# Kernel tuning notes

Hardware: AMD Instinct MI355X
Metric: run time of the kernel (lower is better)

## Reference

```python
"""One inference step of a 1-layer hybrid decoder trunk (Hymba-style parallel head groups).

Layer (post-norm, DeepNorm residual scaling, macaron channel mixing):
  x <- LN1(ALPHA*x + 0.5*SwiGLU_1(x))
  x <- LN2(ALPHA*x + W_out [ RG-LRU group (x) || DSA sparse-attention group (x) ])
  x <- LN3(ALPHA*x + 0.5*SwiGLU_2(x))
One combined input projection w_in whose columns are partitioned as
  [rnn_x | rnn_gate | q | k | v | q_idx | k_idx | w_idx]; one output projection w_out.

Inputs:
  x_prompt (BATCH, SEQ, D_MODEL), x_sample (DEC_BATCH, DEC_SEQ, D_MODEL)
  cache_k, cache_v   (DEPTH, N_POOL, PAGE_SIZE, N_KV_HEADS, HEAD_DIM)  paged attention K/V
  cache_k_idx        (DEPTH, N_POOL, PAGE_SIZE, IDX_DIM)               paged indexer keys
  state_conv         (DEPTH, DEC_BATCH, CONV_W-1, D_RNN)                last conv input rows
  state_rnn          (DEPTH, DEC_BATCH, D_RNN)                          RG-LRU hidden state
  page_table         (DEC_BATCH, N_PAGES) int32, N_PAGES = PAST_LEN // PAGE_SIZE
  then per-layer weights (leading DEPTH axis).
Output tuple:
  (y_prompt (BATCH, SEQ, D_MODEL), y_sample (DEC_BATCH, DEC_SEQ, D_MODEL),
   k_prompt (DEPTH, BATCH, SEQ, N_KV_HEADS, HEAD_DIM), v_prompt (same),
   k_idx_prompt (DEPTH, BATCH, SEQ, IDX_DIM), conv_prompt (DEPTH, BATCH, CONV_W-1, D_RNN),
   rnn_prompt (DEPTH, BATCH, D_RNN),
   k_sample (DEPTH, DEC_BATCH, DEC_SEQ, N_KV_HEADS, HEAD_DIM), v_sample (same),
   k_idx_sample (DEPTH, DEC_BATCH, DEC_SEQ, IDX_DIM), conv_sample (DEPTH, DEC_BATCH, CONV_W-1, D_RNN),
   rnn_sample (DEPTH, DEC_BATCH, D_RNN))
"""
import functools
import jax, jax.numpy as jnp
from jax import lax
import numpy as np

D_MODEL = 2048
BATCH = 2
SEQ = 4096
DEPTH = 1
DEC_BATCH = 32
DEC_SEQ = 4
PAST_LEN = 8192
PAGE_SIZE = 128

D_MIX = D_MODEL
D_RNN = D_MIX // 2
LRU_BLOCKS = 8
LRU_BW = D_RNN // LRU_BLOCKS
CONV_W = 4
LRU_C = 8.0
HEAD_DIM = 128
N_Q_HEADS = (D_MIX - D_RNN) // HEAD_DIM
N_KV_HEADS = 4
GQA_GROUP = N_Q_HEADS // N_KV_HEADS
IDX_HEADS = 8
IDX_DIM = 64
TOPK_MAX = 256
Q_BLOCK = 128
D_FF = 5504
LN_EPS = 1e-5
ALPHA = (2.0 * DEPTH) ** 0.25
BETA = (8.0 * DEPTH) ** -0.25
ATTN_SCALE = HEAD_DIM ** -0.5
IDX_SCALE = IDX_DIM ** -0.5
IDX_W_SCALE = IDX_HEADS ** -0.5
SPLIT_SIZES = (D_RNN, D_RNN, N_Q_HEADS * HEAD_DIM, N_KV_HEADS * HEAD_DIM,
               N_KV_HEADS * HEAD_DIM, IDX_HEADS * IDX_DIM, IDX_DIM, IDX_HEADS)
D_IN = sum(SPLIT_SIZES)
SPLIT_POINTS = tuple(int(s) for s in np.cumsum(SPLIT_SIZES)[:-1])


def layer_norm(x, g, b):
    xf = x.astype(jnp.float32)
    mu = jnp.mean(xf, axis=-1, keepdims=True)
    var = jnp.mean(jnp.square(xf - mu), axis=-1, keepdims=True)
    return ((xf - mu) * lax.rsqrt(var + LN_EPS) * g + b).astype(x.dtype)


def swiglu(x, w_gu, w_down):
    gate, up = jnp.split(x @ w_gu, 2, axis=-1)
    return (jax.nn.silu(gate) * up) @ w_down


def causal_conv(x, buf, w, b):
    T = x.shape[1]
    xp = jnp.concatenate([buf.astype(x.dtype), x], axis=1)
    out = b + w[0] * xp[:, 0:T]
    for j in range(1, CONV_W):
        out = out + w[j] * xp[:, j:j + T]
    return out, xp[:, -(CONV_W - 1):]


def rg_lru(xc, h0, w_a, b_a, w_i, b_i, lam):
    B, T, _ = xc.shape
    xb = xc.reshape(B, T, LRU_BLOCKS, LRU_BW)
    r = jax.nn.sigmoid((jnp.einsum('btnc,ncd->btnd', xb, w_a).reshape(B, T, D_RNN) + b_a).astype(jnp.float32))
    i = jax.nn.sigmoid((jnp.einsum('btnc,ncd->btnd', xb, w_i).reshape(B, T, D_RNN) + b_i).astype(jnp.float32))
    log_a = -LRU_C * r * jax.nn.softplus(-lam.astype(jnp.float32))
    a = jnp.exp(log_a)
    u = jnp.sqrt(-jnp.expm1(2.0 * log_a)) * i * xc.astype(jnp.float32)
    u = u.at[:, 0].add(a[:, 0] * h0.astype(jnp.float32))

    def combine(left, right):
        return (left[0] * right[0], right[0] * left[1] + right[1])

    _, h = lax.associative_scan(combine, (a, u), axis=1)
    return h, h[:, -1]


def indexer_scores(qi, wi, ki):
    s = jax.nn.relu(jnp.einsum('bqhd,bld->bqhl', qi, ki).astype(jnp.float32) * IDX_SCALE)
    return jnp.einsum('bqhl,bqh->bql', s, wi.astype(jnp.float32) * IDX_W_SCALE)


def attend_selected(q, kg, vg, valid):
    B, Q = q.shape[:2]
    qg = q.reshape(B, Q, N_KV_HEADS, GQA_GROUP, HEAD_DIM)
    logits = jnp.einsum('bqngd,bqsnd->bqngs', qg, kg).astype(jnp.float32) * ATTN_SCALE
    logits = jnp.where(valid[:, :, None, None, :], logits, -jnp.inf)
    p = jax.nn.softmax(logits, axis=-1).astype(vg.dtype)
    o = jnp.einsum('bqngs,bqsnd->bqngd', p, vg)
    return o.reshape(B, Q, N_Q_HEADS * HEAD_DIM)


def select_and_attend(q, scores, admissible, t_pos, topk, gather):
    scores = jnp.where(admissible[None], scores, -jnp.inf)
    _, idx = lax.top_k(scores, topk)
    valid = idx <= t_pos[None, :, None]
    kg, vg = gather(idx)
    return attend_selected(q, kg, vg, valid)


def prompt_sparse_attention(q, k, v, qi, ki, wi):
    B, S = q.shape[:2]
    topk = min(TOPK_MAX, S // 4)
    n_blk = S // Q_BLOCK
    key_pos = jnp.arange(S)

    def to_blocks(a):
        return jnp.moveaxis(a.reshape((B, n_blk, Q_BLOCK) + a.shape[2:]), 1, 0)

    def gather(idx):
        take = jax.vmap(lambda rows, ii: rows[ii])
        return take(k, idx), take(v, idx)

    def one_block(args):
        qb, qib, wib, blk = args
        t = blk * Q_BLOCK + jnp.arange(Q_BLOCK)
        scores = indexer_scores(qib, wib, ki)
        admissible = key_pos[None, :] <= t[:, None]
        return select_and_attend(qb, scores, admissible, t, topk, gather)

    out = lax.map(one_block, (to_blocks(q), to_blocks(qi), to_blocks(wi), jnp.arange(n_blk)))
    return jnp.moveaxis(out, 0, 1).reshape(B, S, N_Q_HEADS * HEAD_DIM)


def sample_sparse_attention(q, k, v, qi, ki, wi, cache_k, cache_v, cache_k_idx, page_table):
    B, T = q.shape[:2]
    n_past = page_table.shape[1] * PAGE_SIZE
    L = n_past + T
    topk = min(TOPK_MAX, L // 4)
    past_ki = cache_k_idx[page_table].reshape(B, n_past, IDX_DIM)
    keys_idx = jnp.concatenate([past_ki, ki.astype(past_ki.dtype)], axis=1)
    t = n_past + jnp.arange(T)
    scores = indexer_scores(qi, wi, keys_idx)
    admissible = jnp.arange(L)[None, :] <= t[:, None]

    def gather(idx):
        in_past = idx < n_past
        pidx = jnp.minimum(idx, n_past - 1)
        phys = jax.vmap(lambda pt, ii: pt[ii])(page_table, pidx // PAGE_SIZE)
        off = pidx % PAGE_SIZE
        nidx = jnp.clip(idx - n_past, 0, T - 1)
        take = jax.vmap(lambda rows, ii: rows[ii])

        def pick(pool, new):
            past_rows = pool[phys, off]
            new_rows = take(new, nidx).astype(past_rows.dtype)
            return jnp.where(in_past[..., None, None], past_rows, new_rows)

        return pick(cache_k, k), pick(cache_v, v)

    return select_and_attend(q, scores, admissible, t, topk, gather)


def decoder_layer(x, attn_fn, conv_buf, h0, ln1_g, ln1_b, ffn1_w_gu, ffn1_w_down, w_in,
                  conv_w, conv_b, lru_w_a, lru_b_a, lru_w_i, lru_b_i, lru_lambda, w_out,
                  ln2_g, ln2_b, ffn2_w_gu, ffn2_w_down, ln3_g, ln3_b):
    B, T, _ = x.shape
    x = layer_norm(ALPHA * x + 0.5 * swiglu(x, ffn1_w_gu, ffn1_w_down), ln1_g, ln1_b)
    xr, gr, q, k, v, qi, ki, wi = jnp.split(x @ w_in, SPLIT_POINTS, axis=-1)
    xc, conv_state = causal_conv(xr, conv_buf, conv_w, conv_b)
    h, h_last = rg_lru(xc, h0, lru_w_a, lru_b_a, lru_w_i, lru_b_i, lru_lambda)
    rnn_out = h.astype(x.dtype) * jax.nn.gelu(gr)
    q = q.reshape(B, T, N_Q_HEADS, HEAD_DIM)
    k = k.reshape(B, T, N_KV_HEADS, HEAD_DIM)
    v = v.reshape(B, T, N_KV_HEADS, HEAD_DIM)
    qi = qi.reshape(B, T, IDX_HEADS, IDX_DIM)
    attn_out = attn_fn(q, k, v, qi, ki, wi)
    mix = jnp.concatenate([rnn_out, attn_out.astype(x.dtype)], axis=-1) @ w_out
    x = layer_norm(ALPHA * x + mix, ln2_g, ln2_b)
    x = layer_norm(ALPHA * x + 0.5 * swiglu(x, ffn2_w_gu, ffn2_w_down), ln3_g, ln3_b)
    return x, k, v, ki, conv_state, h_last


def setup_inputs(seed: int = 0) -> dict:
    key = jax.random.key(seed)
    ks = jax.random.split(key, 32)
    n_pages = PAST_LEN // PAGE_SIZE
    n_used = DEC_BATCH * n_pages
    n_pool = n_used + n_used // 4

    def nrm(k, shape, scale):
        return jax.random.normal(k, shape, jnp.float32) * scale

    u = jax.random.uniform(ks[19], (DEPTH, D_RNN), jnp.float32, minval=0.9, maxval=0.999)
    s = u ** (1.0 / LRU_C)
    return {
        'x_prompt': nrm(ks[0], (BATCH, SEQ, D_MODEL), 1.0),
        'x_sample': nrm(ks[1], (DEC_BATCH, DEC_SEQ, D_MODEL), 1.0),
        'cache_k': nrm(ks[2], (DEPTH, n_pool, PAGE_SIZE, N_KV_HEADS, HEAD_DIM), 1.0),
        'cache_v': nrm(ks[3], (DEPTH, n_pool, PAGE_SIZE, N_KV_HEADS, HEAD_DIM), 1.0),
        'cache_k_idx': nrm(ks[4], (DEPTH, n_pool, PAGE_SIZE, IDX_DIM), 1.0),
        'state_conv': nrm(ks[5], (DEPTH, DEC_BATCH, CONV_W - 1, D_RNN), 1.0),
        'state_rnn': nrm(ks[6], (DEPTH, DEC_BATCH, D_RNN), 0.5),
        'page_table': jax.random.permutation(ks[7], n_pool)[:n_used].reshape(DEC_BATCH, n_pages).astype(jnp.int32),
        'ln1_g': 1.0 + nrm(ks[8], (DEPTH, D_MODEL), 0.01),
        'ln1_b': nrm(ks[9], (DEPTH, D_MODEL), 0.01),
        'ffn1_w_gu': nrm(ks[10], (DEPTH, D_MODEL, 2 * D_FF), D_MODEL ** -0.5),
        'ffn1_w_down': nrm(ks[11], (DEPTH, D_FF, D_MODEL), BETA * D_FF ** -0.5),
        'w_in': nrm(ks[12], (DEPTH, D_MODEL, D_IN), D_MODEL ** -0.5),
        'conv_w': nrm(ks[13], (DEPTH, CONV_W, D_RNN), CONV_W ** -0.5),
        'conv_b': nrm(ks[14], (DEPTH, D_RNN), 0.01),
        'lru_w_a': nrm(ks[15], (DEPTH, LRU_BLOCKS, LRU_BW, LRU_BW), LRU_BW ** -0.5),
        'lru_b_a': nrm(ks[16], (DEPTH, D_RNN), 0.01),
        'lru_w_i': nrm(ks[17], (DEPTH, LRU_BLOCKS, LRU_BW, LRU_BW), LRU_BW ** -0.5),
        'lru_b_i': nrm(ks[18], (DEPTH, D_RNN), 0.01),
        'lru_lambda': jnp.log(s) - jnp.log1p(-s),
        'w_out': nrm(ks[20], (DEPTH, D_MIX, D_MODEL), BETA * D_MIX ** -0.5),
        'ln2_g': 1.0 + nrm(ks[21], (DEPTH, D_MODEL), 0.01),
        'ln2_b': nrm(ks[22], (DEPTH, D_MODEL), 0.01),
        'ffn2_w_gu': nrm(ks[23], (DEPTH, D_MODEL, 2 * D_FF), D_MODEL ** -0.5),
        'ffn2_w_down': nrm(ks[24], (DEPTH, D_FF, D_MODEL), BETA * D_FF ** -0.5),
        'ln3_g': 1.0 + nrm(ks[25], (DEPTH, D_MODEL), 0.01),
        'ln3_b': nrm(ks[26], (DEPTH, D_MODEL), 0.01),
    }


def reference(x_prompt, x_sample, cache_k, cache_v, cache_k_idx, state_conv, state_rnn, page_table,
              ln1_g, ln1_b, ffn1_w_gu, ffn1_w_down, w_in, conv_w, conv_b, lru_w_a, lru_b_a,
              lru_w_i, lru_b_i, lru_lambda, w_out, ln2_g, ln2_b, ffn2_w_gu, ffn2_w_down, ln3_g, ln3_b):
    B = x_prompt.shape[0]
    y_p, y_s = x_prompt, x_sample
    kp_l, vp_l, kip_l, cp_l, hp_l = [], [], [], [], []
    ks_l, vs_l, kis_l, cs_l, hs_l = [], [], [], [], []
    for l in range(DEPTH):
        lw = dict(ln1_g=ln1_g[l], ln1_b=ln1_b[l], ffn1_w_gu=ffn1_w_gu[l], ffn1_w_down=ffn1_w_down[l],
                  w_in=w_in[l], conv_w=conv_w[l], conv_b=conv_b[l], lru_w_a=lru_w_a[l],
                  lru_b_a=lru_b_a[l], lru_w_i=lru_w_i[l], lru_b_i=lru_b_i[l],
                  lru_lambda=lru_lambda[l], w_out=w_out[l], ln2_g=ln2_g[l], ln2_b=ln2_b[l],
                  ffn2_w_gu=ffn2_w_gu[l], ffn2_w_down=ffn2_w_down[l], ln3_g=ln3_g[l], ln3_b=ln3_b[l])
        y_p, kp, vp, kip, cp, hp = decoder_layer(
            y_p, prompt_sparse_attention,
            jnp.zeros((B, CONV_W - 1, D_RNN), y_p.dtype), jnp.zeros((B, D_RNN), jnp.float32), **lw)
        sample_attn = functools.partial(sample_sparse_attention, cache_k=cache_k[l], cache_v=cache_v[l],
                                        cache_k_idx=cache_k_idx[l], page_table=page_table)
        y_s, ksm, vsm, kism, csm, hsm = decoder_layer(y_s, sample_attn, state_conv[l], state_rnn[l], **lw)
        kp_l.append(kp); vp_l.append(vp); kip_l.append(kip); cp_l.append(cp); hp_l.append(hp)
        ks_l.append(ksm); vs_l.append(vsm); kis_l.append(kism); cs_l.append(csm); hs_l.append(hsm)
    return (y_p, y_s,
            jnp.stack(kp_l), jnp.stack(vp_l), jnp.stack(kip_l), jnp.stack(cp_l), jnp.stack(hp_l),
            jnp.stack(ks_l), jnp.stack(vs_l), jnp.stack(kis_l), jnp.stack(cs_l), jnp.stack(hs_l))
```

## Files before the change

kernel.hip:

```cpp
#include <hip/hip_runtime.h>
#include <stdint.h>

namespace pg8 {
#define PG8_LAS __attribute__((address_space(3)))
typedef unsigned short bf16_t;
typedef short bf16x8 __attribute__((ext_vector_type(8)));
typedef float f32x4 __attribute__((ext_vector_type(4)));
typedef unsigned u32x4 __attribute__((ext_vector_type(4)));
constexpr int BM = 256, BK = 64, HALF = 128, HTB = HALF * BK * 2  , STAGE_BYTES = 8 * HTB, NXCD = 8, WGM = 8;

__host__ __device__ __forceinline__ int lds_byte(int r, int c) { const int st = (r >> 4) * 2 + (c >> 5), rr = r & 15, cc = c & 31, ob = rr * 64 + cc * 2; return st * 1024 + (ob ^ (((ob >> 9) & 1) << 5)); }
__host__ __device__ __forceinline__ void stage_rc(int b, int& R, int& C) { const int st = b / 1024, sb = b % 1024, swz = sb ^ (((sb >> 9) & 1) << 5); R = (st >> 1) * 16 + swz / 64; C = (st & 1) * 32 + (swz % 64) / 2; }
__host__ __device__ __forceinline__ int perm32(int rho) { const int n = rho >> 4, i = rho & 15; return 8 * (i >> 2) + 4 * n + (i & 3); }

struct Unit { int pm, pn; };
struct Gemm { const bf16_t* A; const bf16_t* Bt; int M, N, K; };

struct StaticOrder {
    int nM, nN, nwg, G, c;
    __host__ __device__ void init(int M, int N, int G_, int c_) { nM = M / BM; nN = N / BM; nwg = nM * nN; G = G_; c = c_; }
    __host__ __device__ bool next(int i, Unit& u) const {
        const long L = (long)i * G + c; if (L >= nwg) return false;
        int wgid = (int)L; { const int q = nwg / NXCD, r = nwg % NXCD, xcd = wgid % NXCD, off = wgid / NXCD; wgid = (xcd < r ? xcd * (q + 1) : r * (q + 1) + (xcd - r) * q) + off; }
        const int nig = WGM * nN, gid = wgid / nig, fm = gid * WGM, gsz = (nM - fm) < WGM ? (nM - fm) : WGM;
        u.pm = fm + ((wgid % nig) % gsz); u.pn = (wgid % nig) / gsz; return true;
    }
    __device__ __forceinline__ void a_ready(const Unit&) const {}
    __device__ __forceinline__ void done(const Unit&) const {}
};

__device__ __forceinline__ unsigned cvt_pk_bf16(float lo, float hi) { unsigned r; asm volatile("v_cvt_pk_bf16_f32 %0, %1, %2" : "=v"(r) : "v"(lo), "v"(hi)); return r; }
typedef float f32x2 __attribute__((ext_vector_type(2)));

template <class Epi, class Sched, bool ALIGN_EPI = false, bool SP2 = false>
__device__ __forceinline__ void gemm_phase(PG8_LAS unsigned char* lds, const Gemm g, const Sched& S, const Epi& E) {
    const int tid = threadIdx.x, wid = __builtin_amdgcn_readfirstlane(tid >> 6), lane = tid & 63, wr = wid >> 2, wc = wid & 3, fr = lane & 15, fq = lane >> 4;
    const int K = g.K, nt = K / BK;
    unsigned voffA[2], voffB[2];
#pragma unroll
    for (int i = 0; i < 2; ++i) { int R, C; stage_rc(tid * 16 + i * 8192, R, C); const int Rb = Epi::PERM ? ((R & ~31) + perm32(R & 31)) : R;
        voffA[i] = (unsigned)(R * K + C) * 2u; voffB[i] = (unsigned)(Rb * K + C) * 2u; }
    const size_t kstep = (size_t)(BK * 2);
    const size_t hstep = (size_t)HALF * K * 2;
    const size_t tstep = 2 * hstep;
    const unsigned ldsw = (unsigned)wid * 1024u;
    const int aoff = lds_byte(wr * 64 + fr, fq * 8), boff = lds_byte(wc * 32 + fr, fq * 8);
#define PG8_SA(b, h) (((b) * 2 + (h)) * HTB)
#define PG8_SB(b, h) ((4 + (b) * 2 + (h)) * HTB)
#define PG8_STAGE(bufoff, gbase, voff) do { _Pragma("unroll") for (int _i = 0; _i < 2; ++_i) \
        __builtin_amdgcn_global_load_lds((const unsigned*)((const char*)(gbase) + (voff)[_i]), (PG8_LAS unsigned*)(lds + (bufoff) + ldsw + _i * 8192), 16, 0, 0); } while (0)
#define PG8_LDA(dst, b, h) do { _Pragma("unroll") for (int m = 0; m < 4; ++m) _Pragma("unroll") for (int k = 0; k < 2; ++k) dst[m][k] = *(const PG8_LAS bf16x8*)(lds + PG8_SA(b, h) + aoff + m * 2048 + k * 1024); } while (0)
#define PG8_LDB(dst, b, h) do { _Pragma("unroll") for (int n = 0; n < 2; ++n) _Pragma("unroll") for (int k = 0; k < 2; ++k) dst[n][k] = *(const PG8_LAS bf16x8*)(lds + PG8_SB(b, h) + boff + n * 2048 + k * 1024); } while (0)
#define PG8_MMA(ai, bj, At, Bt) do { __builtin_amdgcn_s_setprio(1); _Pragma("unroll") for (int m = 0; m < 4; ++m) _Pragma("unroll") for (int n = 0; n < 2; ++n) _Pragma("unroll") for (int k = 0; k < 2; ++k) \
        acc[ai][bj][m][n] = __builtin_amdgcn_mfma_f32_16x16x32_bf16(Bt[n][k], At[m][k], acc[ai][bj][m][n], 0, 0, 0); __builtin_amdgcn_s_setprio(0); } while (0)
#define PG8_WAIT_V(n) asm volatile("s_waitcnt vmcnt(" #n ")" ::: "memory")
#define PG8_WAIT_L(n) asm volatile("s_waitcnt lgkmcnt(" #n ")" ::: "memory")
#define PG8_BAR __builtin_amdgcn_s_barrier()
#define PG8_SCHED __builtin_amdgcn_sched_barrier(0)
    Unit cur, nxt; int ui = 0;
    if (!S.next(0, cur)) return;
    f32x4 acc[2][2][4][2];
#pragma unroll
    for (int a = 0; a < 2; ++a)
#pragma unroll
        for (int b = 0; b < 2; ++b)
#pragma unroll
            for (int m = 0; m < 4; ++m)
#pragma unroll
                for (int n = 0; n < 2; ++n) acc[a][b][m][n] = (f32x4){0.f, 0.f, 0.f, 0.f};
    bf16x8 At[4][2], B0[2][2], B1[2][2];
    const char* cA = (const char*)g.A + (size_t)cur.pm * tstep; const char* cB = (const char*)g.Bt + (size_t)cur.pn * tstep;
    S.a_ready(cur);
    if constexpr (SP2) {
        PG8_STAGE(PG8_SB(0, 0), cB, voffB); PG8_STAGE(PG8_SB(0, 1), cB + hstep, voffB); PG8_STAGE(PG8_SA(0, 0), cA, voffA); PG8_STAGE(PG8_SA(0, 1), cA + hstep, voffA);
        if (wr == 1) PG8_BAR;
        PG8_WAIT_V(2); PG8_BAR;
        PG8_STAGE(PG8_SB(1, 0), cB + kstep, voffB); PG8_STAGE(PG8_SA(1, 0), cA + kstep, voffA); PG8_STAGE(PG8_SB(1, 1), cB + hstep + kstep, voffB);
        PG8_WAIT_V(6); PG8_BAR;
    } else {
        PG8_STAGE(PG8_SB(0, 0), cB, voffB); PG8_STAGE(PG8_SA(0, 0), cA, voffA); PG8_STAGE(PG8_SB(0, 1), cB + hstep, voffB); PG8_STAGE(PG8_SA(0, 1), cA + hstep, voffA);
        if (wr == 1) PG8_BAR;
        PG8_WAIT_V(4); PG8_BAR;
        PG8_STAGE(PG8_SB(1, 0), cB + kstep, voffB); PG8_STAGE(PG8_SA(1, 0), cA + kstep, voffA); PG8_STAGE(PG8_SB(1, 1), cB + hstep + kstep, voffB);
        PG8_WAIT_V(6); PG8_BAR;
    }
    for (;;) {
        const bool has_next = S.next(ui + 1, nxt);
        const char* nA = has_next ? (const char*)g.A + (size_t)nxt.pm * tstep : cA; const char* nB = has_next ? (const char*)g.Bt + (size_t)nxt.pn * tstep : cB;
        for (int t = 0; t < nt; t += 2) {
            const bool last = (t == nt - 2);
            const char* a1 = cA + (size_t)(t + 1) * kstep;
            const char* a2 = last ? nA : cA + (size_t)(t + 2) * kstep; const char* b2 = last ? nB : cB + (size_t)(t + 2) * kstep;
            const char* a3 = a2 + kstep; const char* b3 = b2 + kstep;
            if (last && has_next) S.a_ready(nxt);
            if constexpr (SP2) {
            PG8_LDB(B0, 0, 0); PG8_LDB(B1, 0, 1); PG8_SCHED; PG8_LDA(At, 0, 0); PG8_STAGE(PG8_SA(1, 1), a1 + hstep, voffA);
            PG8_WAIT_V(8); PG8_WAIT_L(0); PG8_BAR; PG8_MMA(0, 0, At, B0); PG8_MMA(0, 1, At, B1); PG8_BAR; PG8_SCHED;
            PG8_LDA(At, 0, 1); PG8_STAGE(PG8_SB(0, 0), b2, voffB); PG8_STAGE(PG8_SB(0, 1), b2 + hstep, voffB); PG8_STAGE(PG8_SA(0, 0), a2, voffA);
            PG8_WAIT_V(8); PG8_WAIT_L(0); PG8_BAR; PG8_MMA(1, 0, At, B0); PG8_MMA(1, 1, At, B1); PG8_BAR; PG8_SCHED;
            PG8_LDB(B0, 1, 0); PG8_LDB(B1, 1, 1); PG8_SCHED; PG8_LDA(At, 1, 0); PG8_STAGE(PG8_SA(0, 1), a2 + hstep, voffA);
            PG8_WAIT_V(8); PG8_WAIT_L(0); PG8_BAR; PG8_MMA(0, 0, At, B0); PG8_MMA(0, 1, At, B1); PG8_BAR; PG8_SCHED;
            PG8_LDA(At, 1, 1); PG8_STAGE(PG8_SB(1, 0), b3, voffB); PG8_STAGE(PG8_SB(1, 1), b3 + hstep, voffB); PG8_STAGE(PG8_SA(1, 0), a3, voffA);
            PG8_WAIT_V(8); PG8_WAIT_L(0); PG8_BAR; PG8_MMA(1, 0, At, B0); PG8_MMA(1, 1, At, B1); PG8_BAR; PG8_SCHED;
            } else {
            PG8_LDB(B0, 0, 0); PG8_SCHED; PG8_LDA(At, 0, 0); PG8_STAGE(PG8_SA(1, 1), a1 + hstep, voffA);
            PG8_WAIT_L(8); PG8_BAR; PG8_WAIT_L(0); PG8_MMA(0, 0, At, B0); PG8_BAR; PG8_SCHED;
            PG8_LDB(B1, 0, 1); PG8_STAGE(PG8_SB(0, 0), b2, voffB);
            PG8_BAR; PG8_WAIT_L(0); PG8_MMA(0, 1, At, B1); PG8_BAR;
            PG8_LDA(At, 0, 1); PG8_STAGE(PG8_SA(0, 0), a2, voffA);
            PG8_BAR; PG8_WAIT_L(0); PG8_MMA(1, 0, At, B0); PG8_BAR; PG8_SCHED;
            PG8_STAGE(PG8_SB(0, 1), b2 + hstep, voffB);
            PG8_WAIT_V(6); PG8_BAR; PG8_MMA(1, 1, At, B1); PG8_BAR;
            PG8_LDB(B0, 1, 0); PG8_SCHED; PG8_LDA(At, 1, 0); PG8_STAGE(PG8_SA(0, 1), a2 + hstep, voffA);
            PG8_WAIT_L(8); PG8_BAR; PG8_WAIT_L(0); PG8_MMA(0, 0, At, B0); PG8_BAR; PG8_SCHED;
            PG8_LDB(B1, 1, 1); PG8_STAGE(PG8_SB(1, 0), b3, voffB);
            PG8_BAR; PG8_WAIT_L(0); PG8_MMA(0, 1, At, B1); PG8_BAR;
            PG8_LDA(At, 1, 1); PG8_STAGE(PG8_SA(1, 0), a3, voffA);
            PG8_BAR; PG8_WAIT_L(0); PG8_MMA(1, 0, At, B0); PG8_BAR; PG8_SCHED;
            PG8_STAGE(PG8_SB(1, 1), b3 + hstep, voffB);
            PG8_WAIT_V(6); PG8_BAR; PG8_MMA(1, 1, At, B1); PG8_BAR;
            }
        }
        if constexpr (ALIGN_EPI) { if (wr == 0) PG8_BAR; }
        if constexpr (!Epi::AFTER_DRAIN) { E(acc, cur, wr, wc, fr, fq); S.done(cur); }
        if (!has_next) break;
#pragma unroll
        for (int a = 0; a < 2; ++a)
#pragma unroll
            for (int b = 0; b < 2; ++b)
#pragma unroll
                for (int m = 0; m < 4; ++m)
#pragma unroll
                    for (int n = 0; n < 2; ++n) acc[a][b][m][n] = (f32x4){0.f, 0.f, 0.f, 0.f};
        cur = nxt; cA = nA; cB = nB; ++ui;
        if constexpr (ALIGN_EPI) { if (wr == 1) PG8_BAR; }
    }
    PG8_WAIT_V(0);
    if constexpr (!ALIGN_EPI) { if (wr == 0) PG8_BAR; }
    PG8_BAR;
    if constexpr (Epi::AFTER_DRAIN) { E.fused(acc, cur, wr, wc, fr, fq, lds, wid, lane); S.done(cur); }
#undef PG8_SA
#undef PG8_SB
#undef PG8_STAGE
#undef PG8_LDA
#undef PG8_LDB
#undef PG8_MMA
#undef PG8_WAIT_V
#undef PG8_WAIT_L
#undef PG8_BAR
#undef PG8_SCHED
}

}

#define XB_TMO      128
#define XB_XCNT(j)  (256  + 64 * (j))
#define XB_XSUB(j)  (1280 + 64 * (j))
#define XB_XGEN(j)  (2304 + 64 * (j))
#define XB_TOP      3328
#define XB_TOPGEN   3392
#define XCD_BAR_WORDS 3456
#define XB_SPIN_CAP (1u << 18)
#define LAS __attribute__((address_space(3)))

__device__ __forceinline__ unsigned xb_ld(unsigned* p)              { return __hip_atomic_load(p, __ATOMIC_RELAXED, __HIP_MEMORY_SCOPE_AGENT); }
__device__ __forceinline__ unsigned xb_add(unsigned* p, unsigned v) { return __hip_atomic_fetch_add(p, v, __ATOMIC_RELAXED, __HIP_MEMORY_SCOPE_AGENT); }
__device__ __forceinline__ unsigned xb_xcc_id() { return (unsigned)__builtin_amdgcn_s_getreg((3 << 11) | 20) & 0xFu; }
#define XB_SPIN(cond, bar) do { unsigned _sp = 0; while (cond) { __builtin_amdgcn_s_sleep(1); \
    if ((++_sp & 255u) == 0u) { if (xb_ld(&(bar)[XB_TMO])) break; if (_sp > XB_SPIN_CAP) { atomicAdd(&(bar)[XB_TMO], 1u); break; } } } } while (0)

struct XcdBarrier {
    unsigned* bar; unsigned x;
    volatile LAS unsigned* st;
};

__device__ __forceinline__ XcdBarrier xcd_barrier_post(unsigned* bar, volatile LAS unsigned* st) {
    XcdBarrier b; b.bar = bar; b.x = xb_xcc_id(); b.st = st;
    if (threadIdx.x == 0) (void)xb_add(&bar[XB_XCNT(b.x)], 1u);
    return b;
}
__device__ __forceinline__ void xcd_barrier_complete(unsigned* bar, unsigned x, unsigned& nloc, unsigned& nx) {
    const unsigned G = gridDim.x * gridDim.y * gridDim.z;
    unsigned sum, cnt, mine, sp = 0u;
    for (;;) {
        sum = 0u; cnt = 0u; mine = 0u;
#pragma unroll
        for (unsigned j = 0; j < 16; ++j) { const unsigned c = xb_ld(&bar[XB_XCNT(j)]); sum += c; cnt += (c > 0u) ? 1u : 0u; mine = (j == x) ? c : mine; }
        if (sum == G) break;
        __builtin_amdgcn_s_sleep(1);
        if ((++sp & 255u) == 0u) { if (xb_ld(&bar[XB_TMO])) break; if (sp > XB_SPIN_CAP) { atomicAdd(&bar[XB_TMO], 1u); break; } }
    }
    nloc = mine > 0u ? mine : 1u; nx = cnt > 0u ? cnt : 1u;
}

__device__ __forceinline__ void xcd_barrier(const XcdBarrier& b) {
    asm volatile("s_waitcnt vmcnt(0)" ::: "memory");
    __syncthreads();
    if (threadIdx.x == 0) {
        unsigned* bar = b.bar;
        __builtin_amdgcn_s_waitcnt(0);
        unsigned nloc = b.st[0], nx = b.st[1];
        if (nloc == 0u) { xcd_barrier_complete(bar, b.x, nloc, nx); b.st[0] = nloc; b.st[1] = nx; }
        const unsigned old = xb_add(&bar[XB_XSUB(b.x)], 1u);
        const unsigned gen = old / nloc;
        if (old + 1u == (gen + 1u) * nloc) {
            __builtin_amdgcn_fence(__ATOMIC_RELEASE, "agent");
            asm volatile("s_waitcnt vmcnt(0)" ::: "memory");
            const unsigned og = xb_add(&bar[XB_TOP], 1u);
            const unsigned tg = og / nx;
            if (og + 1u == (tg + 1u) * nx) xb_add(&bar[XB_TOPGEN], 1u);
            else XB_SPIN(xb_ld(&bar[XB_TOPGEN]) == tg, bar);
            __builtin_amdgcn_fence(__ATOMIC_ACQUIRE, "agent");
            xb_add(&bar[XB_XGEN(b.x)], 1u);
            asm volatile("s_waitcnt vmcnt(0)" ::: "memory");
        } else {
            XB_SPIN(xb_ld(&bar[XB_XGEN(b.x)]) == gen, bar);
            __builtin_amdgcn_fence(__ATOMIC_ACQUIRE, "agent");
            asm volatile("s_waitcnt vmcnt(0)" ::: "memory");
        }
    }
    __syncthreads();
}


namespace {
typedef unsigned short bf16_t;
typedef float f32x4 __attribute__((ext_vector_type(4)));
typedef unsigned u32x4 __attribute__((ext_vector_type(4)));
typedef unsigned u32x2 __attribute__((ext_vector_type(2)));

constexpr int D = 2048, SEQ = 4096, NB = 2, MP = NB * SEQ, DB = 32, DS = 4, MS = DB * DS, MT = MP + MS, MPAD = 8448;
constexpr int DFF = 5504, DRNN = 1024, HD = 128, NKV = 4, IDH = 8, IDD = 64, DIN = 4680, DINP = 4864;
constexpr int NPAGES = 64, PAGE = 128, NPAST = NPAGES * PAGE, LS = NPAST + DS, TOPK = 256;
constexpr int C_XR = 0, C_GR = 1024, C_Q = 2048, C_K = 3072, C_V = 3584, C_QI = 4096, C_KI = 4608, C_WI = 4672;
constexpr float ALPHA = 1.189207115002721f, LN_EPS = 1e-5f, ATTN_SCALE = 0.08838834764831845f, IDX_SCALE = 0.125f, IDX_W_SCALE = 0.35355339059327373f;
constexpr size_t O_YP = 0, O_YS = 16777216, O_KP = 17039360, O_VP = 21233664, O_KIP = 25427968, O_CP = 25952256, O_HP = 25958400,
                 O_KS = 25960448, O_VS = 26025984, O_KIS = 26091520, O_CS = 26099712, O_HS = 26198016;
constexpr int SCS_LD = 8256;
constexpr int ZLD = DINP;

constexpr size_t al256(size_t x) { return (x + 255) & ~(size_t)255; }
constexpr size_t WS_CTL = 0;
constexpr size_t CTL_BYTES = 65536;
constexpr size_t WS_WGU1 = WS_CTL + CTL_BYTES;
constexpr size_t WS_WD1 = WS_WGU1 + al256((size_t)2 * DFF * D * 2);
constexpr size_t WS_WIN = WS_WD1 + al256((size_t)D * DFF * 2);
constexpr size_t WS_WOUT = WS_WIN + al256((size_t)DINP * D * 2);
constexpr size_t WS_WGU2 = WS_WOUT + al256((size_t)D * D * 2);
constexpr size_t WS_WD2 = WS_WGU2 + al256((size_t)2 * DFF * D * 2);
constexpr size_t WS_XB = WS_WD2 + al256((size_t)D * DFF * 2);
constexpr size_t WS_H = WS_XB + al256((size_t)MPAD * D * 2);
constexpr size_t WS_T = WS_H + al256((size_t)MPAD * DFF * 2);
constexpr size_t WS_X1 = WS_T + al256((size_t)MPAD * D * 4);
constexpr size_t WS_X2 = WS_X1 + al256((size_t)MPAD * D * 4);
constexpr size_t WS_Z = WS_X2 + al256((size_t)MPAD * D * 4);
constexpr size_t WS_CATB = WS_Z + al256((size_t)MPAD * DINP * 4);
constexpr size_t WS_HL = WS_CATB + al256((size_t)MPAD * D * 2);
constexpr size_t WS_PP = WS_HL + al256((size_t)MT * DRNN * 4);
constexpr size_t WS_GI = WS_PP + al256((size_t)MT * DRNN * 4);
constexpr size_t WS_SCP = WS_GI + al256((size_t)MT * DRNN * 4);
constexpr size_t WS_SCS = WS_SCP + al256((size_t)MP * SEQ * 4);
constexpr size_t WS_SEL = WS_SCS + al256((size_t)MS * SCS_LD * 4);
constexpr size_t WS_NSEL = WS_SEL + al256((size_t)MT * TOPK * 4);
constexpr size_t WS_SUMA = WS_NSEL + al256((size_t)MT * 4);
constexpr size_t WS_SUMH = WS_SUMA + al256((size_t)130 * DRNN * 4);
constexpr size_t WS_WAT = WS_SUMH + al256((size_t)130 * DRNN * 4);
constexpr size_t WS_WIT = WS_WAT + al256((size_t)8 * 128 * 128 * 2);
constexpr size_t WS_BM = WS_WIT + al256((size_t)8 * 128 * 128 * 2);
constexpr size_t WS_QB = WS_BM + al256((size_t)MP * 64 * 8);
constexpr size_t WS_KB = WS_QB + al256((size_t)MP * 1024 * 2);
constexpr size_t WS_VB = WS_KB + al256((size_t)MP * 512 * 2);
constexpr size_t WS_END = WS_VB + al256((size_t)MP * 512 * 2);
constexpr size_t WS_CTR = WS_CTL + 32768;

constexpr int NWAVES = 8, NTHREADS = 512;
#ifndef REP_G
#define REP_G 1
#endif
#ifndef REP_T
#define REP_T 1
#endif
#ifndef REP_5
#define REP_5 2
#endif
constexpr int LDS_STAGE = 131072, LDS_MISC = 134144, LDS_BYTES = 135168;

struct Params {
    const float* in[27];
    float* out;
    unsigned char* ws;
    int ph_lo, ph_hi, li, pad_;
};

__device__ __forceinline__ unsigned cvt_pk_bf16(float lo, float hi) { unsigned r; asm volatile("v_cvt_pk_bf16_f32 %0, %1, %2" : "=v"(r) : "v"(lo), "v"(hi)); return r; }
__device__ __forceinline__ float sigmoidf_(float x) { return 1.0f / (1.0f + expf(-x)); }
__device__ __forceinline__ float gelu_tanh(float x) { return 0.5f * x * (1.0f + tanhf(0.7978845608028654f * (x + 0.044715f * x * x * x))); }
__device__ __forceinline__ bf16_t f2bf(float f) { return (bf16_t)(cvt_pk_bf16(f, 0.f) & 0xffffu); }

struct EpiSwiGLU {
    static constexpr bool PERM = true, AFTER_DRAIN = false;
    bf16_t* H;
    __device__ __forceinline__ void operator()(const f32x4 (&acc)[2][2][4][2], const pg8::Unit& u, int wr, int wc, int fr, int fq) const {
        const int row0 = u.pm * 256 + wr * 64 + fr, col0 = u.pn * 128 + wc * 32 + 8 * fq;
#pragma unroll
        for (int ai = 0; ai < 2; ++ai)
#pragma unroll
            for (int m = 0; m < 4; ++m) {
                bf16_t* rowp = H + (size_t)(row0 + ai * 128 + m * 16) * DFF + col0;
                float h[8];
#pragma unroll
                for (int n = 0; n < 2; ++n)
#pragma unroll
                    for (int j = 0; j < 4; ++j) {
                        const float g = acc[ai][0][m][n][j], up = acc[ai][1][m][n][j];
                        const float sg = __builtin_amdgcn_rcpf(1.0f + __builtin_amdgcn_exp2f(-1.4426950408889634f * g));
                        h[n * 4 + j] = g * sg * up;
                    }
                u32x4 w; w.x = cvt_pk_bf16(h[0], h[1]); w.y = cvt_pk_bf16(h[2], h[3]); w.z = cvt_pk_bf16(h[4], h[5]); w.w = cvt_pk_bf16(h[6], h[7]);
                *(u32x4*)rowp = w;
            }
    }
};
struct EpiResid {
    static constexpr bool PERM = false, AFTER_DRAIN = false;
    const float* Xp; const float* Xs; float* T; float s;
    __device__ __forceinline__ void operator()(const f32x4 (&acc)[2][2][4][2], const pg8::Unit& u, int wr, int wc, int fr, int fq) const {
        const int row0 = u.pm * 256 + wr * 64 + fr, col0 = u.pn * 256 + wc * 32 + 4 * fq;
#pragma unroll
        for (int ai = 0; ai < 2; ++ai)
#pragma unroll
            for (int m = 0; m < 4; ++m) {
                const int row = row0 + ai * 128 + m * 16;
                if (row < MT) {
                    const float* xr = (row < MP) ? Xp + (size_t)row * D + col0 : Xs + (size_t)(row - MP) * D + col0;
                    float* tr = T + (size_t)row * D + col0;
#pragma unroll
                    for (int bj = 0; bj < 2; ++bj)
#pragma unroll
                        for (int n = 0; n < 2; ++n) { const f32x4 xv = *(const f32x4*)(xr + bj * 128 + n * 16); *(f32x4*)(tr + bj * 128 + n * 16) = xv * ALPHA + acc[ai][bj][m][n] * s; }
                }
            }
    }
};
struct EpiF32 {
    static constexpr bool PERM = false, AFTER_DRAIN = false;
    float* C; int ldc;
    __device__ __forceinline__ void operator()(const f32x4 (&acc)[2][2][4][2], const pg8::Unit& u, int wr, int wc, int fr, int fq) const {
        const int row0 = u.pm * 256 + wr * 64 + fr, col0 = u.pn * 256 + wc * 32 + 4 * fq;
#pragma unroll
        for (int ai = 0; ai < 2; ++ai)
#pragma unroll
            for (int m = 0; m < 4; ++m) {
                float* rowp = C + (size_t)(row0 + ai * 128 + m * 16) * ldc + col0;
#pragma unroll
                for (int bj = 0; bj < 2; ++bj)
#pragma unroll
                    for (int n = 0; n < 2; ++n) *(f32x4*)(rowp + bj * 128 + n * 16) = acc[ai][bj][m][n];
            }
    }
};

template <int MODE>
__device__ __forceinline__ void transpose_cvt(const float* __restrict__ W, int K, int N, int Npad, bf16_t* __restrict__ Wt, PG8_LAS float* tile) {
    const int tid = threadIdx.x, ntn = Npad / 64, ntk = K / 64, ntiles = ntn * ntk;
    for (int t = blockIdx.x; t < ntiles; t += gridDim.x) {
        const int tn = t % ntn, tk = t / ntn, n0 = tn * 64, k0 = tk * 64;
        int s0;
        if (MODE == 1) { const int tile256 = n0 >> 8, j = n0 & 255; s0 = (j < 128) ? tile256 * 128 + j : DFF + tile256 * 128 + (j - 128); } else s0 = n0;
#pragma unroll
        for (int i = 0; i < 8; ++i) {
            const int e = tid + 512 * i, k = e >> 6, n = e & 63;
            tile[k * 65 + n] = (MODE == 1 || s0 + n < N) ? W[(size_t)(k0 + k) * N + s0 + n] : 0.f;
        }
        __syncthreads();
        {
            const int n = tid >> 3, kq = (tid & 7) * 8;
            float v[8];
#pragma unroll
            for (int j = 0; j < 8; ++j) v[j] = tile[(kq + j) * 65 + n];
            u32x4 w; w.x = cvt_pk_bf16(v[0], v[1]); w.y = cvt_pk_bf16(v[2], v[3]); w.z = cvt_pk_bf16(v[4], v[5]); w.w = cvt_pk_bf16(v[6], v[7]);
            *(u32x4*)(Wt + (size_t)(n0 + n) * K + k0 + kq) = w;
        }
        __syncthreads();
    }
}
__device__ __forceinline__ void cvt_x(const float* __restrict__ xp, const float* __restrict__ xs, bf16_t* __restrict__ XB) {
    const size_t n4 = (size_t)MPAD * D / 4;
    for (size_t i = (size_t)blockIdx.x * NTHREADS + threadIdx.x; i < n4; i += (size_t)gridDim.x * NTHREADS) {
        const size_t e = i * 4, row = e / D;
        f32x4 v = (f32x4){0.f, 0.f, 0.f, 0.f};
        if (row < (size_t)MP) v = *(const f32x4*)(xp + e); else if (row < (size_t)MT) v = *(const f32x4*)(xs + (e - (size_t)MP * D));
        u32x2 w; w.x = cvt_pk_bf16(v[0], v[1]); w.y = cvt_pk_bf16(v[2], v[3]);
        *(u32x2*)(XB + e) = w;
    }
}
__device__ __forceinline__ void ln_phase(const float* __restrict__ T, const float* __restrict__ g, const float* __restrict__ b, float* __restrict__ Xo, bf16_t* __restrict__ Xb) {
    const int lane = threadIdx.x & 63, wave = threadIdx.x >> 6;
    f32x4 gv[8], bv[8];
#pragma unroll
    for (int i = 0; i < 8; ++i) { gv[i] = *(const f32x4*)(g + lane * 4 + 256 * i); bv[i] = *(const f32x4*)(b + lane * 4 + 256 * i); }
    for (int row = blockIdx.x * NWAVES + wave; row < MT; row += gridDim.x * NWAVES) {
        const float* tr = T + (size_t)row * D + lane * 4;
        f32x4 v[8]; float s = 0.f;
#pragma unroll
        for (int i = 0; i < 8; ++i) { v[i] = *(const f32x4*)(tr + 256 * i); s += (v[i][0] + v[i][1]) + (v[i][2] + v[i][3]); }
#pragma unroll
        for (int o = 32; o >= 1; o >>= 1) s += __shfl_xor(s, o);
        const float mean = s * (1.0f / D);
        float q = 0.f;
#pragma unroll
        for (int i = 0; i < 8; ++i) { const f32x4 d = v[i] - mean; q += (d[0] * d[0] + d[1] * d[1]) + (d[2] * d[2] + d[3] * d[3]); }
#pragma unroll
        for (int o = 32; o >= 1; o >>= 1) q += __shfl_xor(q, o);
        const float rstd = rsqrtf(q * (1.0f / D) + LN_EPS);
#pragma unroll
        for (int i = 0; i < 8; ++i) {
            const f32x4 o = (v[i] - mean) * rstd * gv[i] + bv[i];
            if (Xo) *(f32x4*)(Xo + (size_t)row * D + lane * 4 + 256 * i) = o;
            if (Xb) { u32x2 w; w.x = cvt_pk_bf16(o[0], o[1]); w.y = cvt_pk_bf16(o[2], o[3]); *(u32x2*)(Xb + (size_t)row * D + lane * 4 + 256 * i) = w; }
        }
    }
}


typedef short bf16x8 __attribute__((ext_vector_type(8)));
typedef float f32x16 __attribute__((ext_vector_type(16)));
__device__ __forceinline__ int crow(int reg, int h) { return (reg & 3) + 8 * (reg >> 2) + 4 * h; }
constexpr int LRU_CH = 64, LRU_NCHUNK = MT / LRU_CH  , LRU_PCHUNK = MP / LRU_CH  , LRU_CPB = SEQ / LRU_CH  ;
constexpr int L_XCF = 0, L_XCB = 32768, L_AA = 50176, L_UU = 82944, XCB_PITCH = 272;
__device__ __forceinline__ void lru_local_unit(const Params& p, PG8_LAS unsigned char* lds, int u) {
    const int tid = threadIdx.x, lane = tid & 63, wave = tid >> 6;
    unsigned char* ws = p.ws;
    const float* Z = (const float*)(ws + WS_Z);
    const float* state_conv = p.in[5]; const float* state_rnn = p.in[6];
    const float* cw = p.in[13]; const float* cb = p.in[14];
    const float* ba = p.in[16]; const float* bi = p.in[18]; const float* lam = p.in[19];
    const bf16_t* WAt = (const bf16_t*)(ws + WS_WAT); const bf16_t* WIt = (const bf16_t*)(ws + WS_WIT);
    float* HL = (float*)(ws + WS_HL); float* PP = (float*)(ws + WS_PP); float* SUMA = (float*)(ws + WS_SUMA); float* SUMH = (float*)(ws + WS_SUMH);
    float* out = p.out;
    PG8_LAS float* XCF = (PG8_LAS float*)(lds + L_XCF); PG8_LAS float* AA = (PG8_LAS float*)(lds + L_AA); PG8_LAS float* UU = (PG8_LAS float*)(lds + L_UU);
    {
        const int ck = u >> 3, nb = u & 7;
        {
            const int c = tid & 127, rg = tid >> 7, ch = nb * 128 + c;
            const float w0 = cw[ch], w1 = cw[DRNN + ch], w2 = cw[2 * DRNN + ch], w3 = cw[3 * DRNN + ch], cbv = cb[ch];
            if (ck < LRU_PCHUNK) {
                const int b = ck / LRU_CPB, t0 = (ck % LRU_CPB) * LRU_CH + rg * 16;
                const float* zc = Z + (size_t)(b * SEQ) * ZLD + C_XR + ch;
                float x0 = (t0 - 3 >= 0) ? zc[(size_t)(t0 - 3) * ZLD] : 0.f, x1 = (t0 - 2 >= 0) ? zc[(size_t)(t0 - 2) * ZLD] : 0.f, x2 = (t0 - 1 >= 0) ? zc[(size_t)(t0 - 1) * ZLD] : 0.f;
#pragma unroll
                for (int i = 0; i < 16; ++i) {
                    const int t = t0 + i, lr = rg * 16 + i;
                    const float x3 = zc[(size_t)t * ZLD];
                    const float xc = cbv + w0 * x0 + w1 * x1 + w2 * x2 + w3 * x3;
                    XCF[lr * 128 + c] = xc;
                    *(PG8_LAS bf16_t*)(lds + L_XCB + lr * XCB_PITCH + c * 2) = f2bf(xc);
                    if (t >= SEQ - 3) out[O_CP + (size_t)(b * 3 + (t - (SEQ - 3))) * DRNN + ch] = x3;
                    x0 = x1; x1 = x2; x2 = x3;
                }
            } else {
#pragma unroll
                for (int i = 0; i < 16; ++i) {
                    const int lr = rg * 16 + i, rs = (ck - LRU_PCHUNK) * LRU_CH + lr, bs = rs >> 2, tt = rs & 3;
                    float xv[4];
#pragma unroll
                    for (int j = 0; j < 4; ++j) { const int pp = tt + j; xv[j] = (pp < 3) ? state_conv[(size_t)(bs * 3 + pp) * DRNN + ch] : Z[(size_t)(MP + bs * DS + pp - 3) * ZLD + C_XR + ch]; }
                    const float xc = cbv + w0 * xv[0] + w1 * xv[1] + w2 * xv[2] + w3 * xv[3];
                    XCF[lr * 128 + c] = xc;
                    *(PG8_LAS bf16_t*)(lds + L_XCB + lr * XCB_PITCH + c * 2) = f2bf(xc);
                    if (tt >= 1) out[O_CS + (size_t)(bs * 3 + (tt - 1)) * DRNN + ch] = xv[3];
                }
            }
        }
        __syncthreads();
        {
            const int mt = wave >> 2, nt = wave & 3, r = lane & 31, kh = lane >> 5;
            f32x16 acc_a, acc_i;
#pragma unroll
            for (int i = 0; i < 16; ++i) { acc_a[i] = 0.f; acc_i[i] = 0.f; }
            const bf16_t* wa = WAt + (size_t)nb * 16384 + (size_t)(nt * 32 + r) * 128 + kh * 8;
            const bf16_t* wi = WIt + (size_t)nb * 16384 + (size_t)(nt * 32 + r) * 128 + kh * 8;
#pragma unroll
            for (int ks = 0; ks < 8; ++ks) {
                const bf16x8 af = *(const PG8_LAS bf16x8*)(lds + L_XCB + (mt * 32 + r) * XCB_PITCH + (ks * 16 + kh * 8) * 2);
                const bf16x8 bfa = *(const bf16x8*)(wa + ks * 16);
                const bf16x8 bfi = *(const bf16x8*)(wi + ks * 16);
                acc_a = __builtin_amdgcn_mfma_f32_32x32x16_bf16(af, bfa, acc_a, 0, 0, 0);
                acc_i = __builtin_amdgcn_mfma_f32_32x32x16_bf16(af, bfi, acc_i, 0, 0, 0);
            }
            const int col = nt * 32 + r, ch = nb * 128 + col, hh = lane >> 5;
            const float l = lam[ch], sp = (-l > 20.f) ? -l : log1pf(expf(-l)), bac = ba[ch], bic = bi[ch];
#pragma unroll
            for (int i = 0; i < 16; ++i) {
                const int lr = mt * 32 + crow(i, hh);
                const float xc = XCF[lr * 128 + col];
                const float rg = sigmoidf_(acc_a[i] + bac), ig = sigmoidf_(acc_i[i] + bic);
                const float log_a = -8.0f * rg * sp;
                AA[lr * 128 + col] = expf(log_a);
                UU[lr * 128 + col] = sqrtf(-expm1f(2.0f * log_a)) * ig * xc;
            }
        }
        __syncthreads();
        if (tid < 128) {
            const int c = tid, ch = nb * 128 + c;
            if (ck < LRU_PCHUNK) {
                float h = 0.f, P = 1.f;
#pragma unroll 8
                for (int lr = 0; lr < LRU_CH; ++lr) {
                    const float a = AA[lr * 128 + c], uu = UU[lr * 128 + c];
                    h = a * h + uu; P *= a;
                    const size_t g = (size_t)(ck * LRU_CH + lr) * DRNN + ch;
                    HL[g] = h; PP[g] = P;
                }
                SUMA[(size_t)ck * DRNN + ch] = P; SUMH[(size_t)ck * DRNN + ch] = h;
            } else {
                float h = 0.f;
#pragma unroll 8
                for (int lr = 0; lr < LRU_CH; ++lr) {
                    const int rs = (ck - LRU_PCHUNK) * LRU_CH + lr, bs = rs >> 2, tt = rs & 3;
                    if (tt == 0) h = state_rnn[(size_t)bs * DRNN + ch];
                    const float a = AA[lr * 128 + c], uu = UU[lr * 128 + c];
                    h = a * h + uu;
                    const size_t g = (size_t)(ck * LRU_CH + lr) * DRNN + ch;
                    HL[g] = h; PP[g] = 0.f;
                    if (tt == 3) out[O_HS + (size_t)bs * DRNN + ch] = h;
                }
                SUMA[(size_t)ck * DRNN + ch] = 0.f; SUMH[(size_t)ck * DRNN + ch] = 0.f;
            }
        }
        __syncthreads();
    }
}
__device__ __forceinline__ void lru_fixup_unit(const Params& p, int ck) {
    const int tid = threadIdx.x, ch = tid * 2;
    unsigned char* ws = p.ws;
    const float* Z = (const float*)(ws + WS_Z);
    const float* HL = (const float*)(ws + WS_HL); const float* PP = (const float*)(ws + WS_PP); const float* SUMA = (const float*)(ws + WS_SUMA); const float* SUMH = (const float*)(ws + WS_SUMH);
    bf16_t* CATB = (bf16_t*)(ws + WS_CATB);
    typedef float f32x2 __attribute__((ext_vector_type(2)));
    f32x2 carry = (f32x2){0.f, 0.f};
    const bool prompt = ck < LRU_PCHUNK;
    if (prompt) {
        const int b = ck / LRU_CPB, kk = ck % LRU_CPB;
#pragma unroll 4
        for (int j = 0; j < kk; ++j) {
            const f32x2 A = *(const f32x2*)(SUMA + (size_t)(b * LRU_CPB + j) * DRNN + ch), Hh = *(const f32x2*)(SUMH + (size_t)(b * LRU_CPB + j) * DRNN + ch);
            carry = A * carry + Hh;
        }
    }
#pragma unroll 4
    for (int lr = 0; lr < LRU_CH; ++lr) {
        const size_t grow = (size_t)(ck * LRU_CH + lr);
        const f32x2 hl = *(const f32x2*)(HL + grow * DRNN + ch), pp = *(const f32x2*)(PP + grow * DRNN + ch), gr = *(const f32x2*)(Z + grow * ZLD + C_GR + ch);
        const f32x2 h = hl + pp * carry;
        *(unsigned*)(CATB + grow * D + ch) = cvt_pk_bf16(h.x * gelu_tanh(gr.x), h.y * gelu_tanh(gr.y));
        if (prompt && (ck % LRU_CPB) == LRU_CPB - 1 && lr == LRU_CH - 1) *(f32x2*)(p.out + O_HP + (size_t)(ck / LRU_CPB) * DRNN + ch) = h;
    }
}


constexpr int IDX_SPLIT = 3;
constexpr int SCP_LD = 4096, SCS_LDL = 8200;
__device__ __forceinline__ unsigned fkey(float f) { const unsigned u = __float_as_uint(f); return (u & 0x80000000u) ? ~u : (u | 0x80000000u); }
__device__ __forceinline__ int mbcnt64(unsigned long long m) { return (int)__builtin_amdgcn_mbcnt_hi((unsigned)(m >> 32), __builtin_amdgcn_mbcnt_lo((unsigned)m, 0u)); }
template <int NB> __device__ __forceinline__ int wave_sum_small(unsigned c) {
    int t = 0;
#pragma unroll
    for (int b = 0; b < NB; ++b) t += __popcll(__ballot((c >> b) & 1u)) << b;
    return t;
}
__device__ __forceinline__ void split8(const f32x4 a, const f32x4 b, bf16x8& hi, bf16x8& lo) {
    u32x4 h; h.x = cvt_pk_bf16(a[0], a[1]); h.y = cvt_pk_bf16(a[2], a[3]); h.z = cvt_pk_bf16(b[0], b[1]); h.w = cvt_pk_bf16(b[2], b[3]);
    u32x4 l;
    l.x = cvt_pk_bf16(a[0] - __uint_as_float(h.x << 16), a[1] - __uint_as_float(h.x & 0xffff0000u));
    l.y = cvt_pk_bf16(a[2] - __uint_as_float(h.y << 16), a[3] - __uint_as_float(h.y & 0xffff0000u));
    l.z = cvt_pk_bf16(b[0] - __uint_as_float(h.z << 16), b[1] - __uint_as_float(h.z & 0xffff0000u));
    l.w = cvt_pk_bf16(b[2] - __uint_as_float(h.w << 16), b[3] - __uint_as_float(h.w & 0xffff0000u));
    hi = __builtin_bit_cast(bf16x8, h); lo = __builtin_bit_cast(bf16x8, l);
}
struct IdxQ { bf16x8 hi[4], lo[4]; float w[16]; };
struct IdxRaw { f32x4 v[8]; };
__device__ __forceinline__ void idx_load_q(IdxQ& q, const float* Z, int grow0, int lane) {
    const int rho = lane & 31, kh = lane >> 5, ql = 2 * ((rho >> 2) & 1) + (rho >> 4), head = 4 * ((rho >> 3) & 1) + (rho & 3);
    const float* src = Z + (size_t)(grow0 + ql) * ZLD + C_QI + head * IDD + kh * 8;
#pragma unroll
    for (int ks = 0; ks < 4; ++ks) { const f32x4 a = *(const f32x4*)(src + ks * 16), b = *(const f32x4*)(src + ks * 16 + 4); split8(a, b, q.hi[ks], q.lo[ks]); }
#pragma unroll
    for (int e = 0; e < 2; ++e) {
        const float* wsrc = Z + (size_t)(grow0 + 2 * kh + e) * ZLD + C_WI;
        const f32x4 a = *(const f32x4*)wsrc, b = *(const f32x4*)(wsrc + 4);
#pragma unroll
        for (int i = 0; i < 4; ++i) { q.w[e * 8 + i] = a[i] * IDX_W_SCALE; q.w[e * 8 + 4 + i] = b[i] * IDX_W_SCALE; }
    }
}
__device__ __forceinline__ void idx_load_raw(IdxRaw& raw, const float* kp) {
#pragma unroll
    for (int ks = 0; ks < 4; ++ks) {
        raw.v[2 * ks] = (f32x4){0.f, 0.f, 0.f, 0.f}; raw.v[2 * ks + 1] = raw.v[2 * ks];
        if (kp) { raw.v[2 * ks] = *(const f32x4*)(kp + ks * 16); raw.v[2 * ks + 1] = *(const f32x4*)(kp + ks * 16 + 4); }
    }
}
__device__ __forceinline__ void idx_cvt_key(const IdxRaw& raw, bf16x8 (&khi)[4], bf16x8 (&klo)[4]) {
#pragma unroll
    for (int ks = 0; ks < 4; ++ks) split8(raw.v[2 * ks], raw.v[2 * ks + 1], khi[ks], klo[ks]);
}
__device__ __forceinline__ void idx_tile(const IdxQ& q, const bf16x8 (&khi)[4], const bf16x8 (&klo)[4], float (&s)[2]) {
    f32x16 acc;
#pragma unroll
    for (int i = 0; i < 16; ++i) acc[i] = 0.f;
#pragma unroll
    for (int ks = 0; ks < 4; ++ks) {
        acc = __builtin_amdgcn_mfma_f32_32x32x16_bf16(q.hi[ks], khi[ks], acc, 0, 0, 0);
        if (IDX_SPLIT == 3) { acc = __builtin_amdgcn_mfma_f32_32x32x16_bf16(q.hi[ks], klo[ks], acc, 0, 0, 0); acc = __builtin_amdgcn_mfma_f32_32x32x16_bf16(q.lo[ks], khi[ks], acc, 0, 0, 0); }
    }
#pragma unroll
    for (int e = 0; e < 2; ++e) {
        float t = 0.f;
#pragma unroll
        for (int i = 0; i < 8; ++i) t += fmaxf(acc[e * 8 + i] * IDX_SCALE, 0.f) * q.w[e * 8 + i];
        s[e] = t;
    }
}
template <int NJ>
__device__ __forceinline__ void select_row(const PG8_LAS float* sc, int n, int lane, unsigned long long* bm_row) {
    constexpr int NG = (NJ + 7) / 8;
    unsigned v[NJ];
    const int nj = (n + 63) >> 6, ng = (nj + 7) >> 3;
    const PG8_LAS float* pl = sc + lane;
#pragma unroll
    for (int j = 0; j < NJ; ++j) { const unsigned k = fkey(pl[j * 64]); v[j] = (lane < n - j * 64) ? k : 0u; }
    unsigned T = 1u; int need = 1 << 30;
    if (n > TOPK) {
        unsigned prefix = 0u; bool exact = false;
        for (int bit = 31; bit >= 0; --bit) {
            const unsigned cand = prefix | (1u << bit);
            unsigned c = 0u;
#pragma unroll
            for (int g = 0; g < NG; ++g) if (g < ng) {
#pragma unroll
                for (int jj = 0; jj < 8; ++jj) if (g * 8 + jj < NJ) c += (v[g * 8 + jj] >= cand) ? 1u : 0u;
            }
            const int cnt = wave_sum_small<7>(c);
            if (cnt >= TOPK) prefix = cand;
            if (cnt == TOPK) { exact = true; break; }
        }
        T = prefix;
        if (!exact) {
            unsigned c = 0u;
#pragma unroll
            for (int g = 0; g < NG; ++g) if (g < ng) {
#pragma unroll
                for (int jj = 0; jj < 8; ++jj) if (g * 8 + jj < NJ) c += (v[g * 8 + jj] > T) ? 1u : 0u;
            }
            need = TOPK - wave_sum_small<7>(c);
        }
    }
    int base_eq = 0; unsigned long long mymask = 0ull;
#pragma unroll
    for (int j = 0; j < NJ; ++j) if (j < nj) {
        const bool gt = v[j] > T, eq = v[j] == T;
        const unsigned long long eqm = __ballot(eq);
        const bool s = gt || (eq && (base_eq + mbcnt64(eqm)) < need);
        const unsigned long long sm = __ballot(s);
        base_eq += __popcll(eqm);
        if (lane == j) mymask = sm;
    }
    bm_row[lane] = mymask;
}
__device__ __forceinline__ void select_row_wg(const PG8_LAS float* sc, int n, PG8_LAS int* sel, volatile PG8_LAS int* red) {
    constexpr int NC = 17;
    const int lane = threadIdx.x & 63, wave = __builtin_amdgcn_readfirstlane(threadIdx.x >> 6);
    unsigned v[NC];
    const PG8_LAS float* pl = sc + wave * NC * 64 + lane;
    const int nrem = n - wave * NC * 64;
#pragma unroll
    for (int j = 0; j < NC; ++j) { const unsigned k = fkey(pl[j * 64]); v[j] = (lane < nrem - j * 64) ? k : 0u; }
    unsigned prefix = 0u; bool exact = false; int it = 0;
    for (int bit = 31; bit >= 0; --bit, ++it) {
        const unsigned cand = prefix | (1u << bit);
        unsigned c = 0u;
#pragma unroll
        for (int j = 0; j < NC; ++j) c += (v[j] >= cand) ? 1u : 0u;
        const int wc = wave_sum_small<5>(c);
        if (lane == 0) red[(it & 1) * 8 + wave] = wc;
        __syncthreads();
        int cnt = 0;
#pragma unroll
        for (int w = 0; w < 8; ++w) cnt += red[(it & 1) * 8 + w];
        if (cnt >= TOPK) prefix = cand;
        if (cnt == TOPK) { exact = true; break; }
    }
    const unsigned T = prefix;
    unsigned cg = 0u, ce = 0u;
#pragma unroll
    for (int j = 0; j < NC; ++j) { cg += (v[j] > T) ? 1u : 0u; ce += (v[j] == T) ? 1u : 0u; }
    const int wg_ = wave_sum_small<5>(cg), we_ = wave_sum_small<5>(ce);
    __syncthreads();
    if (lane == 0) { red[16 + wave] = wg_; red[24 + wave] = we_; }
    __syncthreads();
    int tot_gt = 0, eq_before = 0, gt_before = 0;
#pragma unroll
    for (int w = 0; w < 8; ++w) { const int g = red[16 + w], e = red[24 + w]; tot_gt += g; if (w < wave) { gt_before += g; eq_before += e; } }
    const int need = exact ? (1 << 30) : TOPK - tot_gt;
    int base_sel = gt_before + (eq_before < need ? eq_before : need), base_eq = eq_before;
    int ln = lane; asm volatile("" : "+v"(ln));
#pragma unroll
    for (int j = 0; j < NC; ++j) {
        const bool gt = v[j] > T, eq = v[j] == T;
        const unsigned long long eqm = __ballot(eq);
        const bool s = gt || (eq && (base_eq + mbcnt64(eqm)) < need);
        const unsigned long long sm = __ballot(s);
        if (s) sel[base_sel + mbcnt64(sm)] = (wave * NC + j) * 64 + ln;
        base_eq += __popcll(eqm); base_sel += __popcll(sm);
    }
    __syncthreads();
}
__device__ __forceinline__ void idx_sample_score_unit(const Params& p, int bs, int pg8) {
    const int lane = threadIdx.x & 63, wave = __builtin_amdgcn_readfirstlane(threadIdx.x >> 6), r = lane & 31, kh = lane >> 5;
    const float* Z = (const float*)(p.ws + WS_Z); float* SCS = (float*)(p.ws + WS_SCS);
    const float* cache_ki = p.in[4]; const int* page_table = (const int*)p.in[7];
    IdxQ q; idx_load_q(q, Z, MP + bs * DS, lane);
    const int pg = pg8 * 8 + wave, phys = page_table[bs * NPAGES + pg];
    const float* pbase = cache_ki + (size_t)phys * PAGE * IDD + (size_t)r * IDD + kh * 8;
    float* out0 = SCS + (size_t)(bs * DS + 2 * kh) * SCS_LD;
    IdxRaw raw; idx_load_raw(raw, pbase);
    bf16x8 khi[4], klo[4];
#pragma unroll
    for (int tt = 0; tt < 4; ++tt) {
        idx_cvt_key(raw, khi, klo);
        if (tt < 3) idx_load_raw(raw, pbase + (size_t)(tt + 1) * 32 * IDD);
        float s[2]; idx_tile(q, khi, klo, s);
        const int col = pg * PAGE + tt * 32 + r;
        out0[col] = s[0]; out0[SCS_LD + col] = s[1];
    }
    if (pg8 == 0 && wave == 0) {
        idx_load_raw(raw, r < DS ? Z + (size_t)(MP + bs * DS + r) * ZLD + C_KI + kh * 8 : nullptr);
        idx_cvt_key(raw, khi, klo);
        float s[2]; idx_tile(q, khi, klo, s);
        if (r < DS) { out0[NPAST + r] = s[0]; out0[SCS_LD + NPAST + r] = s[1]; }
    }
}
__device__ __forceinline__ void idx_prompt_unit(const Params& p, PG8_LAS unsigned char* lds, int s) {
    const int lane = threadIdx.x & 63, wave = __builtin_amdgcn_readfirstlane(threadIdx.x >> 6), r = lane & 31, kh = lane >> 5;
    const float* Z = (const float*)(p.ws + WS_Z); unsigned long long* BM = (unsigned long long*)(p.ws + WS_BM);
    PG8_LAS float* sc = (PG8_LAS float*)lds;
    const int b = s & 1, q0 = (s >> 1) * 8, grow0 = b * SEQ + q0, ntile = (q0 + 8 + 31) >> 5;
    IdxQ qa, qb; idx_load_q(qa, Z, grow0, lane); idx_load_q(qb, Z, grow0 + 4, lane);
    const float* kbase = Z + (size_t)(b * SEQ + r) * ZLD + C_KI + kh * 8;
    IdxRaw raw;
    if (wave < ntile) idx_load_raw(raw, kbase + (size_t)wave * 32 * ZLD);
    bf16x8 khi[4], klo[4];
    for (int t = wave; t < ntile; t += NWAVES) {
        idx_cvt_key(raw, khi, klo);
        if (t + NWAVES < ntile) idx_load_raw(raw, kbase + (size_t)(t + NWAVES) * 32 * ZLD);
        float sa[2], sb[2]; idx_tile(qa, khi, klo, sa); idx_tile(qb, khi, klo, sb);
        const int col = t * 32 + r;
        sc[(2 * kh) * SCP_LD + col] = sa[0]; sc[(2 * kh + 1) * SCP_LD + col] = sa[1];
        sc[(4 + 2 * kh) * SCP_LD + col] = sb[0]; sc[(5 + 2 * kh) * SCP_LD + col] = sb[1];
    }
    __syncthreads();
    select_row<64>(sc + wave * SCP_LD, q0 + wave + 1, lane, BM + (size_t)(grow0 + wave) * 64);
}
__device__ __forceinline__ void copy_kv_phase(const Params& p) {
    const float* Z = (const float*)(p.ws + WS_Z); float* out = p.out;
    bf16_t* QBb = (bf16_t*)(p.ws + WS_QB); bf16_t* KBb = (bf16_t*)(p.ws + WS_KB); bf16_t* VBb = (bf16_t*)(p.ws + WS_VB);
    for (size_t i = (size_t)blockIdx.x * NTHREADS + threadIdx.x; i < (size_t)MP * 512; i += (size_t)gridDim.x * NTHREADS) {
        const int row = (int)(i >> 9), c4 = (int)(i & 511);
        const f32x4 v = *(const f32x4*)(Z + (size_t)row * ZLD + C_Q + c4 * 4);
        u32x2 w; w.x = cvt_pk_bf16(v[0], v[1]); w.y = cvt_pk_bf16(v[2], v[3]);
        if (c4 < 256) *(u32x2*)(QBb + (size_t)row * 1024 + c4 * 4) = w;
        else if (c4 < 384) *(u32x2*)(KBb + (size_t)row * 512 + (c4 - 256) * 4) = w;
        else *(u32x2*)(VBb + (size_t)row * 512 + (c4 - 384) * 4) = w;
    }
    for (size_t i = (size_t)blockIdx.x * NTHREADS + threadIdx.x; i < (size_t)MT * 272; i += (size_t)gridDim.x * NTHREADS) {
        const int row = (int)(i / 272), c4 = (int)(i % 272);
        const float* z = Z + (size_t)row * ZLD;
        const bool pr = row < MP; const int rr = pr ? row : row - MP;
        if (c4 < 128) *(f32x4*)(out + (pr ? O_KP : O_KS) + (size_t)rr * 512 + c4 * 4) = *(const f32x4*)(z + C_K + c4 * 4);
        else if (c4 < 256) *(f32x4*)(out + (pr ? O_VP : O_VS) + (size_t)rr * 512 + (c4 - 128) * 4) = *(const f32x4*)(z + C_V + (c4 - 128) * 4);
        else *(f32x4*)(out + (pr ? O_KIP : O_KIS) + (size_t)rr * 64 + (c4 - 256) * 4) = *(const f32x4*)(z + C_KI + (c4 - 256) * 4);
    }
}
__device__ __forceinline__ unsigned wq_next(unsigned* ctr, PG8_LAS unsigned char* lds) {
    volatile PG8_LAS unsigned* slot = (volatile PG8_LAS unsigned*)(lds + LDS_MISC + 64);
    __syncthreads();
    if (threadIdx.x == 0) *slot = atomicAdd(ctr, 1u);
    __syncthreads();
    return *slot;
}

constexpr int G_SC = 0, G_SEL = 32800, G_RED = 33824, G_QS = 34304, G_PS = 38400, G_KP = 46592, G_VP = 48640, G_OP = 50688;
__device__ __forceinline__ void sample_row_unit(const Params& p, PG8_LAS unsigned char* lds, int rs) {
    const int tid = threadIdx.x, lane = tid & 63, wave = tid >> 6;
    unsigned char* ws = p.ws;
    const float* Z = (const float*)(ws + WS_Z); const float* SCS = (const float*)(ws + WS_SCS);
    const float* cache_k = p.in[2]; const float* cache_v = p.in[3]; const int* page_table = (const int*)p.in[7];
    bf16_t* CATB = (bf16_t*)(ws + WS_CATB);
    const int row = MP + rs, b = rs / DS, n = NPAST + (rs % DS) + 1;
    PG8_LAS float* sc = (PG8_LAS float*)(lds + G_SC);
    PG8_LAS int* sel = (PG8_LAS int*)(lds + G_SEL);
    PG8_LAS float* qs = (PG8_LAS float*)(lds + G_QS);
    PG8_LAS float* ps = (PG8_LAS float*)(lds + G_PS);
    PG8_LAS unsigned long long* kps = (PG8_LAS unsigned long long*)(lds + G_KP);
    PG8_LAS unsigned long long* vps = (PG8_LAS unsigned long long*)(lds + G_VP);
    PG8_LAS float* op = (PG8_LAS float*)(lds + G_OP);
    for (int e = tid; e < SCS_LDL; e += NTHREADS) sc[e] = SCS[(size_t)rs * SCS_LD + e];
    { const float* z = Z + (size_t)row * ZLD; qs[tid] = z[C_Q + tid]; qs[tid + 512] = z[C_Q + 512 + tid]; }
    __syncthreads();
    select_row_wg(sc, n, sel, (volatile PG8_LAS int*)(lds + G_RED));
    if (tid < TOPK) {
        const int idx = sel[tid];
        const float* kp; const float* vp;
        if (idx < NPAST) { const size_t prow = (size_t)page_table[b * NPAGES + idx / PAGE] * PAGE + (idx % PAGE); kp = cache_k + prow * 512; vp = cache_v + prow * 512; }
        else { const size_t zr = (size_t)(MP + b * DS + idx - NPAST); kp = Z + zr * ZLD + C_K; vp = Z + zr * ZLD + C_V; }
        kps[tid] = (unsigned long long)kp; vps[tid] = (unsigned long long)vp;
    }
    __syncthreads();
    {
        const int j = tid & 255, hg = tid >> 8;
        const float* kp = (const float*)kps[j] + hg * 256;
#pragma unroll
        for (int n2 = 0; n2 < 2; ++n2) {
            float d0 = 0.f, d1 = 0.f;
            const PG8_LAS float* q0 = qs + (4 * hg + 2 * n2) * HD; const PG8_LAS float* q1 = q0 + HD;
#pragma unroll 8
            for (int d = 0; d < HD; d += 4) {
                const f32x4 k4 = *(const f32x4*)(kp + n2 * HD + d);
                d0 += q0[d] * k4[0] + q0[d + 1] * k4[1] + q0[d + 2] * k4[2] + q0[d + 3] * k4[3];
                d1 += q1[d] * k4[0] + q1[d + 1] * k4[1] + q1[d + 2] * k4[2] + q1[d + 3] * k4[3];
            }
            ps[(4 * hg + 2 * n2) * TOPK + j] = d0 * ATTN_SCALE; ps[(4 * hg + 2 * n2 + 1) * TOPK + j] = d1 * ATTN_SCALE;
        }
    }
    __syncthreads();
    {
        float v[4]; float m = -INFINITY;
#pragma unroll
        for (int i = 0; i < 4; ++i) { v[i] = ps[wave * TOPK + lane + 64 * i]; m = fmaxf(m, v[i]); }
#pragma unroll
        for (int o = 32; o >= 1; o >>= 1) m = fmaxf(m, __shfl_xor(m, o));
        float sum = 0.f;
#pragma unroll
        for (int i = 0; i < 4; ++i) { v[i] = expf(v[i] - m); sum += v[i]; }
#pragma unroll
        for (int o = 32; o >= 1; o >>= 1) sum += __shfl_xor(sum, o);
        const float inv = 1.0f / sum;
#pragma unroll
        for (int i = 0; i < 4; ++i) ps[wave * TOPK + lane + 64 * i] = v[i] * inv;
    }
    __syncthreads();
    {
        const int o4 = tid & 255, kq = tid >> 8, hq = o4 >> 5, d = (o4 & 31) * 4, nkv = hq >> 1;
        f32x4 acc = (f32x4){0.f, 0.f, 0.f, 0.f};
#pragma unroll 8
        for (int j = kq * 128; j < kq * 128 + 128; ++j) acc += *(const f32x4*)((const float*)vps[j] + nkv * HD + d) * ps[hq * TOPK + j];
        if (kq == 1) *(PG8_LAS f32x4*)(op + o4 * 4) = acc;
        __syncthreads();
        if (kq == 0) {
            acc += *(const PG8_LAS f32x4*)(op + o4 * 4);
            u32x2 w; w.x = cvt_pk_bf16(acc[0], acc[1]); w.y = cvt_pk_bf16(acc[2], acc[3]);
            *(u32x2*)(CATB + (size_t)row * D + 1024 + o4 * 4) = w;
        }
    }
    __syncthreads();
}

typedef short s16x4 __attribute__((ext_vector_type(4)));
constexpr int A_KP = 272, A_VP = 320, A_KBYTES = 64 * A_KP, A_VBYTES = 64 * A_VP, A_STAGE = A_KBYTES + A_VBYTES;
constexpr float A_SC = 0.08838834764831845f * 1.4426950408889634f;
__device__ __forceinline__ float xhalf_max(float x) { const auto sw = __builtin_amdgcn_permlane32_swap(__float_as_uint(x), __float_as_uint(x), false, false); return fmaxf(__uint_as_float(sw[0]), __uint_as_float(sw[1])); }
__device__ __forceinline__ float xhalf_sum(float x) { const auto sw = __builtin_amdgcn_permlane32_swap(__float_as_uint(x), __float_as_uint(x), false, false); return __uint_as_float(sw[0]) + __uint_as_float(sw[1]); }
__device__ __forceinline__ void attn_dense_unit(const Params& p, PG8_LAS unsigned char* lds, int b, int n, int qb) {
    const int tid = threadIdx.x, lane = tid & 63, wave = __builtin_amdgcn_readfirstlane(tid >> 6), r = lane & 31, kh = lane >> 5;
    unsigned char* ws = p.ws;
    const bf16_t* QB = (const bf16_t*)(ws + WS_QB); const bf16_t* KB = (const bf16_t*)(ws + WS_KB); const bf16_t* VB = (const bf16_t*)(ws + WS_VB);
    const unsigned long long* BM = (const unsigned long long*)(ws + WS_BM);
    bf16_t* CATB = (bf16_t*)(ws + WS_CATB);
    const int q = qb * 128 + wave * 16 + (r & 15), head = 2 * n + (r >> 4);
    const size_t qrow = (size_t)b * SEQ + q;
    bf16x8 qf[8];
#pragma unroll
    for (int ks = 0; ks < 8; ++ks) qf[ks] = *(const bf16x8*)(QB + qrow * 1024 + head * HD + ks * 16 + kh * 8);
    f32x16 O[4];
#pragma unroll
    for (int dt = 0; dt < 4; ++dt)
#pragma unroll
        for (int i = 0; i < 16; ++i) O[dt][i] = 0.f;
    float m = -INFINITY, l = 0.f;
    const int ntile = 2 * qb + 2, qmax_w = qb * 128 + wave * 16 + 15;
    const int srow = tid >> 4, sch = tid & 15;
    const bf16_t* kg = KB + ((size_t)b * SEQ + srow) * 512 + n * HD + sch * 8;
    const bf16_t* vg = VB + ((size_t)b * SEQ + srow) * 512 + n * HD + sch * 8;
    u32x4 kst[2], vst[2];
#define A_GLOAD(t) do { _Pragma("unroll") for (int _i = 0; _i < 2; ++_i) { kst[_i] = *(const u32x4*)(kg + (size_t)((t) * 64 + _i * 32) * 512); vst[_i] = *(const u32x4*)(vg + (size_t)((t) * 64 + _i * 32) * 512); } } while (0)
#define A_LSTORE(buf) do { _Pragma("unroll") for (int _i = 0; _i < 2; ++_i) { *(PG8_LAS u32x4*)(lds + (buf) * A_STAGE + (srow + _i * 32) * A_KP + sch * 16) = kst[_i]; \
        *(PG8_LAS u32x4*)(lds + (buf) * A_STAGE + A_KBYTES + (srow + _i * 32) * A_VP + sch * 16) = vst[_i]; } } while (0)
    A_GLOAD(0); A_LSTORE(0);
    unsigned long long mw = BM[qrow * 64];
    __syncthreads();
    const int i16 = lane & 15, g2 = (lane >> 4) & 1;
    const int vlane_off = (4 * kh + (i16 >> 2)) * A_VP + (16 * g2 + 4 * (i16 & 3)) * 2;
    for (int t = 0; t < ntile; ++t) {
        const bool more = (t + 1 < ntile);
        if (more) A_GLOAD(t + 1);
        const unsigned long long mw_next = more ? BM[qrow * 64 + t + 1] : 0ull;
        const int buf = t & 1;
        if (t * 64 <= qmax_w) {
            PG8_LAS unsigned char* kb = lds + buf * A_STAGE; PG8_LAS unsigned char* vb = kb + A_KBYTES;
            f32x16 s0, s1;
#pragma unroll
            for (int i = 0; i < 16; ++i) { s0[i] = 0.f; s1[i] = 0.f; }
#pragma unroll
            for (int ks = 0; ks < 8; ++ks) {
                const bf16x8 k0 = *(const PG8_LAS bf16x8*)(kb + r * A_KP + (ks * 16 + kh * 8) * 2);
                const bf16x8 k1 = *(const PG8_LAS bf16x8*)(kb + (32 + r) * A_KP + (ks * 16 + kh * 8) * 2);
                s0 = __builtin_amdgcn_mfma_f32_32x32x16_bf16(k0, qf[ks], s0, 0, 0, 0);
                s1 = __builtin_amdgcn_mfma_f32_32x32x16_bf16(k1, qf[ks], s1, 0, 0, 0);
            }
            const unsigned lo = (unsigned)mw >> (4 * kh), hi = (unsigned)(mw >> 32) >> (4 * kh);
            float mx = -INFINITY;
#pragma unroll
            for (int i = 0; i < 16; ++i) {
                const unsigned bit = 1u << ((i & 3) + 8 * (i >> 2));
                s0[i] = (lo & bit) ? s0[i] * A_SC : -INFINITY; s1[i] = (hi & bit) ? s1[i] * A_SC : -INFINITY;
                mx = fmaxf(mx, fmaxf(s0[i], s1[i]));
            }
            mx = xhalf_max(mx);
            const float m_new = fmaxf(m, mx), m_safe = (m_new == -INFINITY) ? 0.f : m_new;
            const float alpha = __builtin_amdgcn_exp2f(m - m_safe);
            float lsum = 0.f;
#pragma unroll
            for (int i = 0; i < 16; ++i) { s0[i] = __builtin_amdgcn_exp2f(s0[i] - m_safe); s1[i] = __builtin_amdgcn_exp2f(s1[i] - m_safe); lsum += s0[i] + s1[i]; }
            l = l * alpha + lsum; m = m_new;
            if (__ballot(alpha != 1.0f) != 0ull) {
#pragma unroll
                for (int dt = 0; dt < 4; ++dt)
#pragma unroll
                    for (int i = 0; i < 16; ++i) O[dt][i] *= alpha;
            }
            bf16x8 pf[2][2];
#pragma unroll
            for (int sx = 0; sx < 2; ++sx) {
                u32x4 w0, w1;
                w0.x = cvt_pk_bf16(s0[8 * sx], s0[8 * sx + 1]); w0.y = cvt_pk_bf16(s0[8 * sx + 2], s0[8 * sx + 3]); w0.z = cvt_pk_bf16(s0[8 * sx + 4], s0[8 * sx + 5]); w0.w = cvt_pk_bf16(s0[8 * sx + 6], s0[8 * sx + 7]);
                w1.x = cvt_pk_bf16(s1[8 * sx], s1[8 * sx + 1]); w1.y = cvt_pk_bf16(s1[8 * sx + 2], s1[8 * sx + 3]); w1.z = cvt_pk_bf16(s1[8 * sx + 4], s1[8 * sx + 5]); w1.w = cvt_pk_bf16(s1[8 * sx + 6], s1[8 * sx + 7]);
                pf[0][sx] = __builtin_bit_cast(bf16x8, w0); pf[1][sx] = __builtin_bit_cast(bf16x8, w1);
            }
#pragma unroll
            for (int st = 0; st < 2; ++st)
#pragma unroll
                for (int sx = 0; sx < 2; ++sx)
#pragma unroll
                    for (int dt = 0; dt < 4; ++dt) {
                        PG8_LAS unsigned char* a = vb + vlane_off + (st * 32 + 16 * sx) * A_VP + dt * 64;
                        const s16x4 vlo = __builtin_amdgcn_ds_read_tr16_b64_v4i16((PG8_LAS s16x4*)a);
                        const s16x4 vhi = __builtin_amdgcn_ds_read_tr16_b64_v4i16((PG8_LAS s16x4*)(a + 8 * A_VP));
                        const bf16x8 vf = __builtin_shufflevector(vlo, vhi, 0, 1, 2, 3, 4, 5, 6, 7);
                        O[dt] = __builtin_amdgcn_mfma_f32_32x32x16_bf16(vf, pf[st][sx], O[dt], 0, 0, 0);
                    }
        }
        if (more) A_LSTORE(buf ^ 1);
        __syncthreads();
        mw = mw_next;
    }
#undef A_GLOAD
#undef A_LSTORE
    const float inv = 1.0f / xhalf_sum(l);
    bf16_t* orow = CATB + qrow * D + 1024 + head * HD;
#pragma unroll
    for (int dt = 0; dt < 4; ++dt)
#pragma unroll
        for (int a = 0; a < 4; ++a) {
            u32x2 w; w.x = cvt_pk_bf16(O[dt][4 * a] * inv, O[dt][4 * a + 1] * inv); w.y = cvt_pk_bf16(O[dt][4 * a + 2] * inv, O[dt][4 * a + 3] * inv);
            *(u32x2*)(orow + 32 * dt + 8 * a + 4 * kh) = w;
        }
}
__device__ __forceinline__ void attn_phase(const Params& p, PG8_LAS unsigned char* lds) {
    const int G = gridDim.x;
    for (int u = blockIdx.x; u < 256; u += G) { const int qb = 31 - (u >> 3), bn = u & 7; attn_dense_unit(p, lds, bn >> 2, bn & 3, qb); }
    unsigned* ctr = (unsigned*)(p.ws + WS_CTR);
    for (;;) {
        const unsigned idx = wq_next(ctr, lds);
        if (idx >= (unsigned)(MS + LRU_NCHUNK)) break;
        if (idx < (unsigned)MS) sample_row_unit(p, lds, (int)idx); else lru_fixup_unit(p, (int)idx - MS);
    }
}
__device__ __forceinline__ void mid1_phase(const Params& p, PG8_LAS unsigned char* lds) {
    unsigned* ctr = (unsigned*)(p.ws + WS_CTR) + 64;
    constexpr unsigned NA = DB * 8, NB_ = MP / 8, NC_ = LRU_NCHUNK * 8;
    for (;;) {
        const unsigned idx = wq_next(ctr, lds);
        if (idx >= NA + NB_ + NC_) break;
        if (idx < NA) idx_sample_score_unit(p, (int)(idx >> 3), (int)(idx & 7));
        else if (idx < NA + NB_) idx_prompt_unit(p, lds, (int)(NB_ - 1 - (idx - NA)));
        else lru_local_unit(p, lds, (int)(idx - NA - NB_));
    }
    copy_kv_phase(p);
}

__device__ __forceinline__ void prep_phase(const Params& p, PG8_LAS unsigned char* lds) {
    unsigned char* ws = p.ws;
    bf16_t* Wgu1 = (bf16_t*)(ws + WS_WGU1); bf16_t* Wd1 = (bf16_t*)(ws + WS_WD1); bf16_t* Win = (bf16_t*)(ws + WS_WIN); bf16_t* Wout = (bf16_t*)(ws + WS_WOUT);
    bf16_t* Wgu2 = (bf16_t*)(ws + WS_WGU2); bf16_t* Wd2 = (bf16_t*)(ws + WS_WD2); bf16_t* XB = (bf16_t*)(ws + WS_XB);
        PG8_LAS float* tile = (PG8_LAS float*)lds;
        transpose_cvt<1>(p.in[10], D, 2 * DFF, 2 * DFF, Wgu1, tile);
        transpose_cvt<0>(p.in[11], DFF, D, D, Wd1, tile);
        transpose_cvt<0>(p.in[12], D, DIN, DINP, Win, tile);
        transpose_cvt<0>(p.in[20], D, D, D, Wout, tile);
        transpose_cvt<1>(p.in[23], D, 2 * DFF, 2 * DFF, Wgu2, tile);
        transpose_cvt<0>(p.in[24], DFF, D, D, Wd2, tile);
        cvt_x(p.in[0], p.in[1], XB);
        for (int n = 0; n < 8; ++n) { transpose_cvt<0>(p.in[15] + n * 16384, 128, 128, 128, (bf16_t*)(ws + WS_WAT) + n * 16384, tile); transpose_cvt<0>(p.in[17] + n * 16384, 128, 128, 128, (bf16_t*)(ws + WS_WIT) + n * 16384, tile); }
    }

__global__ void __launch_bounds__(NTHREADS, 2) mk_fwd(Params p) {
    extern __shared__ __attribute__((aligned(16))) unsigned char lds_raw[];
    PG8_LAS unsigned char* lds = (PG8_LAS unsigned char*)lds_raw;
    unsigned char* ws = p.ws;
    const int lo = p.ph_lo, hi = p.ph_hi;
    const int G = gridDim.x;
    if (threadIdx.x < 4) ((volatile PG8_LAS unsigned*)(lds + LDS_MISC))[threadIdx.x] = 0u;
    __syncthreads();
    XcdBarrier bar = xcd_barrier_post((unsigned*)(ws + WS_CTL) + (size_t)p.li * XCD_BAR_WORDS, (volatile LAS unsigned*)(lds + LDS_MISC));
#define SEAM(k) do { if (lo <= (k) && (k) + 1 < hi) xcd_barrier(bar); } while (0)
    bf16_t* Wgu1 = (bf16_t*)(ws + WS_WGU1); bf16_t* Wd1 = (bf16_t*)(ws + WS_WD1); bf16_t* Win = (bf16_t*)(ws + WS_WIN); bf16_t* Wout = (bf16_t*)(ws + WS_WOUT);
    bf16_t* Wgu2 = (bf16_t*)(ws + WS_WGU2); bf16_t* Wd2 = (bf16_t*)(ws + WS_WD2);
    bf16_t* XB = (bf16_t*)(ws + WS_XB); bf16_t* H = (bf16_t*)(ws + WS_H); float* T = (float*)(ws + WS_T); float* X1 = (float*)(ws + WS_X1); float* X2 = (float*)(ws + WS_X2);
    float* Z = (float*)(ws + WS_Z); bf16_t* CATB = (bf16_t*)(ws + WS_CATB);
#define IN(k) (lo <= (k) && (k) < hi)
    if (IN(0)) { prep_phase(p, lds); if (REP_T > 1) { __syncthreads(); prep_phase(p, lds); } }
    SEAM(0);
    if (IN(1)) {
        pg8::Gemm g{XB, Wgu1, MPAD, 2 * DFF, D}; pg8::StaticOrder S; S.init(MPAD, 2 * DFF, G, (int)blockIdx.x);
        EpiSwiGLU E{H};
        pg8::gemm_phase<EpiSwiGLU, pg8::StaticOrder, true, true>(lds, g, S, E); if (REP_G > 1) { pg8::gemm_phase<EpiSwiGLU, pg8::StaticOrder, true, true>(lds, g, S, E); }
    }
    SEAM(1);
    if (IN(2)) {
        pg8::Gemm g{H, Wd1, MPAD, D, DFF}; pg8::StaticOrder S; S.init(MPAD, D, G, (int)blockIdx.x);
        EpiResid E{p.in[0], p.in[1], T, 0.5f};
        pg8::gemm_phase<EpiResid, pg8::StaticOrder, true, true>(lds, g, S, E); if (REP_G > 1) { pg8::gemm_phase<EpiResid, pg8::StaticOrder, true, true>(lds, g, S, E); }
    }
    SEAM(2);
    if (IN(3)) { ln_phase(T, p.in[8], p.in[9], X1, XB); if (REP_T > 1) ln_phase(T, p.in[8], p.in[9], X1, XB); }
    SEAM(3);
    if (IN(4)) {
        pg8::Gemm g{XB, Win, MPAD, DINP, D}; pg8::StaticOrder S; S.init(MPAD, DINP, G, (int)blockIdx.x);
        EpiF32 E{Z, ZLD};
        pg8::gemm_phase<EpiF32, pg8::StaticOrder, true, true>(lds, g, S, E); if (REP_G > 1) { pg8::gemm_phase<EpiF32, pg8::StaticOrder, true, true>(lds, g, S, E); }
    }
    SEAM(4);
    if (IN(5)) mid1_phase(p, lds);
    SEAM(5);
    if (IN(6)) attn_phase(p, lds);
    SEAM(6);
    if (IN(7)) {
        pg8::Gemm g{CATB, Wout, MPAD, D, D}; pg8::StaticOrder S; S.init(MPAD, D, G, (int)blockIdx.x);
        EpiResid E{X1, X1 + (size_t)MP * D, T, 1.0f};
        pg8::gemm_phase<EpiResid, pg8::StaticOrder, true, true>(lds, g, S, E); if (REP_G > 1) { pg8::gemm_phase<EpiResid, pg8::StaticOrder, true, true>(lds, g, S, E); }
    }
    SEAM(7);
    if (IN(8)) { ln_phase(T, p.in[21], p.in[22], X2, XB); if (REP_T > 1) ln_phase(T, p.in[21], p.in[22], X2, XB); }
    SEAM(8);
    if (IN(9)) {
        pg8::Gemm g{XB, Wgu2, MPAD, 2 * DFF, D}; pg8::StaticOrder S; S.init(MPAD, 2 * DFF, G, (int)blockIdx.x);
        EpiSwiGLU E{H};
        pg8::gemm_phase<EpiSwiGLU, pg8::StaticOrder, true, true>(lds, g, S, E); if (REP_G > 1) { pg8::gemm_phase<EpiSwiGLU, pg8::StaticOrder, true, true>(lds, g, S, E); }
    }
    SEAM(9);
    if (IN(10)) {
        pg8::Gemm g{H, Wd2, MPAD, D, DFF}; pg8::StaticOrder S; S.init(MPAD, D, G, (int)blockIdx.x);
        EpiResid E{X2, X2 + (size_t)MP * D, T, 0.5f};
        pg8::gemm_phase<EpiResid, pg8::StaticOrder, true, true>(lds, g, S, E); if (REP_G > 1) { pg8::gemm_phase<EpiResid, pg8::StaticOrder, true, true>(lds, g, S, E); }
    }
    SEAM(10);
    if (IN(11)) { ln_phase(T, p.in[25], p.in[26], p.out + O_YP, nullptr); if (REP_T > 1) ln_phase(T, p.in[25], p.in[26], p.out + O_YP, nullptr); }
#undef IN
#undef SEAM
}

}

extern "C" void kernel_launch(void* const* d_in, const int* in_sizes, int n_in, void* d_out, int out_size, void* d_ws, size_t ws_size, hipStream_t stream) {
    static int grid = 0;
    if (grid == 0) {
        if (n_in != 27 || ws_size < WS_END) { grid = -1; return; }
        int dev = 0, cus = 0;
        if (hipGetDevice(&dev) != hipSuccess || hipDeviceGetAttribute(&cus, hipDeviceAttributeMultiprocessorCount, dev) != hipSuccess) { grid = -1; return; }
        if (hipFuncSetAttribute((const void*)mk_fwd, hipFuncAttributeMaxDynamicSharedMemorySize, LDS_BYTES) != hipSuccess) { grid = -1; return; }
        (void)hipGetLastError();
        grid = cus;
    }
    if (grid < 0) return;
    float* out = (float*)d_out;
    unsigned char* ws = (unsigned char*)d_ws;

    (void)hipMemsetAsync(ws + WS_CTL, 0, CTL_BYTES, stream);
    Params p{};
    for (int i = 0; i < 27; ++i) p.in[i] = (const float*)d_in[i];
    p.out = out; p.ws = ws;
    int nli = 0;
    auto run = [&](int lo, int hi) { p.ph_lo = lo; p.ph_hi = hi; p.li = nli++; hipLaunchKernelGGL(mk_fwd, dim3(grid), dim3(NTHREADS), LDS_BYTES, stream, p); };
    run(0, 12);
}
```

Measured before the change: 2.185 ms.

## Split-K decode-row GEMM tiles, fuse input-projection epilogue, static mid-phase scheduling

The three N=D GEMMs now use a split-K order for the decode tile row: it is cut into 256-wide K pieces written as partial sums to a workspace slab, and the following LayerNorm reduces them and applies the residual. The input projection epilogue now writes its outputs straight into per-segment buffers (rnn_x, gelu gate, bf16 Q/K/V, indexer query, hi/lo split indexer keys, indexer weights), which removes the wide f32 Z buffer and the later copy pass. The mid phase drops its atomic work queue in favour of static strided assignment, and LayerNorm reloads gamma/beta per row instead of holding them in registers. The intent is to fix the load imbalance of the small decode tile and remove extra passes, at the cost of more workspace traffic and a larger workspace requirement.

```diff
diff --git a/kernel.hip b/kernel.hip
--- a/kernel.hip
+++ b/kernel.hip
@@ -13,17 +13,17 @@
 __host__ __device__ __forceinline__ void stage_rc(int b, int& R, int& C) { const int st = b / 1024, sb = b % 1024, swz = sb ^ (((sb >> 9) & 1) << 5); R = (st >> 1) * 16 + swz / 64; C = (st & 1) * 32 + (swz % 64) / 2; }
 __host__ __device__ __forceinline__ int perm32(int rho) { const int n = rho >> 4, i = rho & 15; return 8 * (i >> 2) + 4 * n + (i & 3); }
 
-struct Unit { int pm, pn; };
+struct Unit { int pm, pn, k0, nt, aux; };
 struct Gemm { const bf16_t* A; const bf16_t* Bt; int M, N, K; };
 
 struct StaticOrder {
-    int nM, nN, nwg, G, c;
-    __host__ __device__ void init(int M, int N, int G_, int c_) { nM = M / BM; nN = N / BM; nwg = nM * nN; G = G_; c = c_; }
-    __host__ __device__ bool next(int i, Unit& u) const {
+    int nM, nN, nwg, G, c, ntk;
+    __host__ __device__ __forceinline__ void init(int M, int N, int G_, int c_, int K_ = 0) { nM = M / BM; nN = N / BM; nwg = nM * nN; G = G_; c = c_; ntk = K_ / BK; }
+    __host__ __device__ __forceinline__ bool next(int i, Unit& u) const {
         const long L = (long)i * G + c; if (L >= nwg) return false;
         int wgid = (int)L; { const int q = nwg / NXCD, r = nwg % NXCD, xcd = wgid % NXCD, off = wgid / NXCD; wgid = (xcd < r ? xcd * (q + 1) : r * (q + 1) + (xcd - r) * q) + off; }
         const int nig = WGM * nN, gid = wgid / nig, fm = gid * WGM, gsz = (nM - fm) < WGM ? (nM - fm) : WGM;
-        u.pm = fm + ((wgid % nig) % gsz); u.pn = (wgid % nig) / gsz; return true;
+        u.pm = fm + ((wgid % nig) % gsz); u.pn = (wgid % nig) / gsz; u.k0 = 0; u.nt = ntk; u.aux = -1; return true;
     }
     __device__ __forceinline__ void a_ready(const Unit&) const {}
     __device__ __forceinline__ void done(const Unit&) const {}
@@ -34,8 +34,9 @@
 
 template <class Epi, class Sched, bool ALIGN_EPI = false, bool SP2 = false>
 __device__ __forceinline__ void gemm_phase(PG8_LAS unsigned char* lds, const Gemm g, const Sched& S, const Epi& E) {
-    const int tid = threadIdx.x, wid = __builtin_amdgcn_readfirstlane(tid >> 6), lane = tid & 63, wr = wid >> 2, wc = wid & 3, fr = lane & 15, fq = lane >> 4;
-    const int K = g.K, nt = K / BK;
+    int tid_v = threadIdx.x; asm volatile("" : "+v"(tid_v));
+    const int tid = tid_v, wid = __builtin_amdgcn_readfirstlane(tid >> 6), lane = tid & 63, wr = wid >> 2, wc = wid & 3, fr = lane & 15, fq = lane >> 4;
+    const int K = g.K;
     unsigned voffA[2], voffB[2];
 #pragma unroll
     for (int i = 0; i < 2; ++i) { int R, C; stage_rc(tid * 16 + i * 8192, R, C); const int Rb = Epi::PERM ? ((R & ~31) + perm32(R & 31)) : R;
@@ -69,7 +70,7 @@
 #pragma unroll
                 for (int n = 0; n < 2; ++n) acc[a][b][m][n] = (f32x4){0.f, 0.f, 0.f, 0.f};
     bf16x8 At[4][2], B0[2][2], B1[2][2];
-    const char* cA = (const char*)g.A + (size_t)cur.pm * tstep; const char* cB = (const char*)g.Bt + (size_t)cur.pn * tstep;
+    const char* cA = (const char*)g.A + (size_t)cur.pm * tstep + (size_t)cur.k0 * 2; const char* cB = (const char*)g.Bt + (size_t)cur.pn * tstep + (size_t)cur.k0 * 2;
     S.a_ready(cur);
     if constexpr (SP2) {
         PG8_STAGE(PG8_SB(0, 0), cB, voffB); PG8_STAGE(PG8_SB(0, 1), cB + hstep, voffB); PG8_STAGE(PG8_SA(0, 0), cA, voffA); PG8_STAGE(PG8_SA(0, 1), cA + hstep, voffA);
@@ -86,7 +87,8 @@
     }
     for (;;) {
         const bool has_next = S.next(ui + 1, nxt);
-        const char* nA = has_next ? (const char*)g.A + (size_t)nxt.pm * tstep : cA; const char* nB = has_next ? (const char*)g.Bt + (size_t)nxt.pn * tstep : cB;
+        const char* nA = has_next ? (const char*)g.A + (size_t)nxt.pm * tstep + (size_t)nxt.k0 * 2 : cA; const char* nB = has_next ? (const char*)g.Bt + (size_t)nxt.pn * tstep + (size_t)nxt.k0 * 2 : cB;
+        const int nt = cur.nt;
         for (int t = 0; t < nt; t += 2) {
             const bool last = (t == nt - 2);
             const char* a1 = cA + (size_t)(t + 1) * kstep;
@@ -253,8 +255,14 @@
 constexpr size_t WS_T = WS_H + al256((size_t)MPAD * DFF * 2);
 constexpr size_t WS_X1 = WS_T + al256((size_t)MPAD * D * 4);
 constexpr size_t WS_X2 = WS_X1 + al256((size_t)MPAD * D * 4);
-constexpr size_t WS_Z = WS_X2 + al256((size_t)MPAD * D * 4);
-constexpr size_t WS_CATB = WS_Z + al256((size_t)MPAD * DINP * 4);
+constexpr size_t WS_XR = WS_X2 + al256((size_t)MPAD * D * 4);
+constexpr size_t WS_GG = WS_XR + al256((size_t)MPAD * DRNN * 4);
+constexpr size_t WS_QI = WS_GG + al256((size_t)MPAD * DRNN * 4);
+constexpr size_t WS_WI = WS_QI + al256((size_t)MPAD * 512 * 4);
+constexpr size_t WS_KIH = WS_WI + al256((size_t)MPAD * 8 * 4);
+constexpr size_t WS_KIL = WS_KIH + al256((size_t)MPAD * 64 * 2);
+constexpr size_t WS_ZEND = WS_KIL + al256((size_t)MPAD * 64 * 2);
+constexpr size_t WS_CATB = WS_ZEND;
 constexpr size_t WS_HL = WS_CATB + al256((size_t)MPAD * D * 2);
 constexpr size_t WS_PP = WS_HL + al256((size_t)MT * DRNN * 4);
 constexpr size_t WS_GI = WS_PP + al256((size_t)MT * DRNN * 4);
@@ -268,12 +276,17 @@
 constexpr size_t WS_WIT = WS_WAT + al256((size_t)8 * 128 * 128 * 2);
 constexpr size_t WS_BM = WS_WIT + al256((size_t)8 * 128 * 128 * 2);
 constexpr size_t WS_QB = WS_BM + al256((size_t)MP * 64 * 8);
-constexpr size_t WS_KB = WS_QB + al256((size_t)MP * 1024 * 2);
-constexpr size_t WS_VB = WS_KB + al256((size_t)MP * 512 * 2);
-constexpr size_t WS_END = WS_VB + al256((size_t)MP * 512 * 2);
+constexpr size_t WS_KB = WS_QB + al256((size_t)MPAD * 1024 * 2);
+constexpr size_t WS_VB = WS_KB + al256((size_t)MPAD * 512 * 2);
+constexpr size_t WS_END = WS_VB + al256((size_t)MPAD * 512 * 2);
+constexpr size_t WS_PS = WS_END;
+constexpr size_t WS_END2 = WS_PS + al256((size_t)21 * MS * D * 4);
 constexpr size_t WS_CTR = WS_CTL + 32768;
 
 constexpr int NWAVES = 8, NTHREADS = 512;
+#ifndef MID_DUP
+#define MID_DUP 0
+#endif
 #ifndef REP_G
 #define REP_G 1
 #endif
@@ -293,6 +306,7 @@
 };
 
 __device__ __forceinline__ unsigned cvt_pk_bf16(float lo, float hi) { unsigned r; asm volatile("v_cvt_pk_bf16_f32 %0, %1, %2" : "=v"(r) : "v"(lo), "v"(hi)); return r; }
+__device__ __forceinline__ int fresh_tid() { int t = threadIdx.x; asm volatile("" : "+v"(t)); return t; }
 __device__ __forceinline__ float sigmoidf_(float x) { return 1.0f / (1.0f + expf(-x)); }
 __device__ __forceinline__ float gelu_tanh(float x) { return 0.5f * x * (1.0f + tanhf(0.7978845608028654f * (x + 0.044715f * x * x * x))); }
 __device__ __forceinline__ bf16_t f2bf(float f) { return (bf16_t)(cvt_pk_bf16(f, 0.f) & 0xffffu); }
@@ -360,9 +374,90 @@
     }
 };
 
+
+struct EpiWin {
+    static constexpr bool PERM = false, AFTER_DRAIN = false;
+    float* XR; float* GG; bf16_t* QB; bf16_t* KB; bf16_t* VB; float* QI; bf16_t* KIH; bf16_t* KIL; float* WI; float* out;
+    template <class F> __device__ __forceinline__ void each(const f32x4 (&acc)[2][2][4][2], const pg8::Unit& u, int wr, int wc, int fr, int fq, F f) const {
+        const int row0 = u.pm * 256 + wr * 64 + fr, cl = wc * 32 + 4 * fq;
+#pragma unroll
+        for (int ai = 0; ai < 2; ++ai)
+#pragma unroll
+            for (int m = 0; m < 4; ++m)
+#pragma unroll
+                for (int bj = 0; bj < 2; ++bj)
+#pragma unroll
+                    for (int n = 0; n < 2; ++n) f(row0 + ai * 128 + m * 16, cl + 128 * bj + 16 * n, acc[ai][bj][m][n]);
+    }
+    static __device__ __forceinline__ u32x2 pk4(const f32x4 v) { u32x2 w; w.x = cvt_pk_bf16(v[0], v[1]); w.y = cvt_pk_bf16(v[2], v[3]); return w; }
+    __device__ __forceinline__ void operator()(const f32x4 (&acc)[2][2][4][2], const pg8::Unit& u, int wr, int wc, int fr, int fq) const {
+        const int pn = u.pn;
+        if (pn < 4) each(acc, u, wr, wc, fr, fq, [&](int row, int c, const f32x4 v) { *(f32x4*)(XR + (size_t)row * DRNN + pn * 256 + c) = v; });
+        else if (pn < 8) each(acc, u, wr, wc, fr, fq, [&](int row, int c, const f32x4 v) { *(f32x4*)(GG + (size_t)row * DRNN + (pn - 4) * 256 + c) = (f32x4){gelu_tanh(v[0]), gelu_tanh(v[1]), gelu_tanh(v[2]), gelu_tanh(v[3])}; });
+        else if (pn < 12) each(acc, u, wr, wc, fr, fq, [&](int row, int c, const f32x4 v) { *(u32x2*)(QB + (size_t)row * 1024 + (pn - 8) * 256 + c) = pk4(v); });
+        else if (pn < 16) {
+            bf16_t* B = (pn < 14) ? KB : VB; const size_t op = (pn < 14) ? O_KP : O_VP, os = (pn < 14) ? O_KS : O_VS; const int c0 = (pn & 1) * 256;
+            each(acc, u, wr, wc, fr, fq, [&](int row, int c, const f32x4 v) {
+                *(u32x2*)(B + (size_t)row * 512 + c0 + c) = pk4(v);
+                if (row < MT) *(f32x4*)(out + (row < MP ? op + (size_t)row * 512 : os + (size_t)(row - MP) * 512) + c0 + c) = v; });
+        }
+        else if (pn < 18) each(acc, u, wr, wc, fr, fq, [&](int row, int c, const f32x4 v) { *(f32x4*)(QI + (size_t)row * 512 + (pn - 16) * 256 + c) = v; });
+        else each(acc, u, wr, wc, fr, fq, [&](int row, int c, const f32x4 v) {
+            if (c < 64) {
+                const u32x2 h = pk4(v);
+                u32x2 l; l.x = cvt_pk_bf16(v[0] - __uint_as_float(h.x << 16), v[1] - __uint_as_float(h.x & 0xffff0000u)); l.y = cvt_pk_bf16(v[2] - __uint_as_float(h.y << 16), v[3] - __uint_as_float(h.y & 0xffff0000u));
+                *(u32x2*)(KIH + (size_t)row * 64 + c) = h; *(u32x2*)(KIL + (size_t)row * 64 + c) = l;
+                if (row < MT) *(f32x4*)(out + (row < MP ? O_KIP + (size_t)row * 64 : O_KIS + (size_t)(row - MP) * 64) + c) = v;
+            } else if (c < 72) *(f32x4*)(WI + (size_t)row * 8 + (c - 64)) = v; });
+    }
+};
+
+
+struct SplitOrder {
+    pg8::StaticOrder base; int G, c, nmine, npiece, ntk, nN;
+    __device__ __forceinline__ void init(int N, int K, int G_, int c_) { base.init(MP, N, G_, c_, K); G = G_; c = c_; nN = N / 256; ntk = K / 64; npiece = ntk / 4; nmine = (c_ < base.nwg) ? (base.nwg - c_ + G_ - 1) / G_ : 0; }
+    __device__ __forceinline__ bool next(int i, pg8::Unit& u) const {
+        if (i < nmine) return base.next(i, u);
+        const int mi = (i - nmine) * G + c; if (mi >= npiece * nN) return false;
+        const int kp = mi / nN; u.pm = MP / 256; u.pn = mi % nN; u.k0 = kp * 256; u.nt = (kp == npiece - 1) ? ntk - 4 * (npiece - 1) : 4; u.aux = kp; return true;
+    }
+    __device__ __forceinline__ void a_ready(const pg8::Unit&) const {}
+    __device__ __forceinline__ void done(const pg8::Unit&) const {}
+};
+struct EpiResidSplit {
+    static constexpr bool PERM = false, AFTER_DRAIN = false;
+    const float* X; float* T; float* PS; float s;
+    __device__ __forceinline__ void operator()(const f32x4 (&acc)[2][2][4][2], const pg8::Unit& u, int wr, int wc, int fr, int fq) const {
+        const int col0 = u.pn * 256 + wc * 32 + 4 * fq;
+        if (u.aux < 0) {
+            const int row0 = u.pm * 256 + wr * 64 + fr;
+#pragma unroll
+            for (int ai = 0; ai < 2; ++ai)
+#pragma unroll
+                for (int m = 0; m < 4; ++m) {
+                    const size_t off = (size_t)(row0 + ai * 128 + m * 16) * D + col0;
+#pragma unroll
+                    for (int bj = 0; bj < 2; ++bj)
+#pragma unroll
+                        for (int n = 0; n < 2; ++n) { const f32x4 xv = *(const f32x4*)(X + off + bj * 128 + n * 16); *(f32x4*)(T + off + bj * 128 + n * 16) = xv * ALPHA + acc[ai][bj][m][n] * s; }
+                }
+        } else {
+            float* slab = PS + (size_t)u.aux * MS * D;
+#pragma unroll
+            for (int m = 0; m < 4; ++m) {
+                float* rp = slab + (size_t)(wr * 64 + m * 16 + fr) * D + col0;
+#pragma unroll
+                for (int bj = 0; bj < 2; ++bj)
+#pragma unroll
+                    for (int n = 0; n < 2; ++n) *(f32x4*)(rp + bj * 128 + n * 16) = acc[0][bj][m][n];
+            }
+        }
+    }
+};
+
 template <int MODE>
 __device__ __forceinline__ void transpose_cvt(const float* __restrict__ W, int K, int N, int Npad, bf16_t* __restrict__ Wt, PG8_LAS float* tile) {
-    const int tid = threadIdx.x, ntn = Npad / 64, ntk = K / 64, ntiles = ntn * ntk;
+    const int tid = fresh_tid(), ntn = Npad / 64, ntk = K / 64, ntiles = ntn * ntk;
     for (int t = blockIdx.x; t < ntiles; t += gridDim.x) {
         const int tn = t % ntn, tk = t / ntn, n0 = tn * 64, k0 = tk * 64;
         int s0;
@@ -394,16 +489,30 @@
         *(u32x2*)(XB + e) = w;
     }
 }
-__device__ __forceinline__ void ln_phase(const float* __restrict__ T, const float* __restrict__ g, const float* __restrict__ b, float* __restrict__ Xo, bf16_t* __restrict__ Xb) {
-    const int lane = threadIdx.x & 63, wave = threadIdx.x >> 6;
-    f32x4 gv[8], bv[8];
-#pragma unroll
-    for (int i = 0; i < 8; ++i) { gv[i] = *(const f32x4*)(g + lane * 4 + 256 * i); bv[i] = *(const f32x4*)(b + lane * 4 + 256 * i); }
+__device__ __forceinline__ void ln_phase(const float* __restrict__ T, const float* __restrict__ g, const float* __restrict__ b, float* __restrict__ Xo, bf16_t* __restrict__ Xb,
+                                         const float* __restrict__ PS, int npiece, const float* __restrict__ Xs, float sres) {
+    const int tid_ = fresh_tid(), lane = tid_ & 63, wave = tid_ >> 6;
     for (int row = blockIdx.x * NWAVES + wave; row < MT; row += gridDim.x * NWAVES) {
-        const float* tr = T + (size_t)row * D + lane * 4;
         f32x4 v[8]; float s = 0.f;
-#pragma unroll
-        for (int i = 0; i < 8; ++i) { v[i] = *(const f32x4*)(tr + 256 * i); s += (v[i][0] + v[i][1]) + (v[i][2] + v[i][3]); }
+        if (row < MP) {
+            const float* tr = T + (size_t)row * D + lane * 4;
+#pragma unroll
+            for (int i = 0; i < 8; ++i) v[i] = *(const f32x4*)(tr + 256 * i);
+        } else {
+            const size_t ro = (size_t)(row - MP) * D + lane * 4;
+#pragma unroll
+            for (int i = 0; i < 8; ++i) v[i] = (f32x4){0.f, 0.f, 0.f, 0.f};
+#pragma unroll 1
+            for (int pz = 0; pz < npiece; ++pz) {
+                const float* sp = PS + (size_t)pz * MS * D + ro;
+#pragma unroll
+                for (int i = 0; i < 8; ++i) v[i] += *(const f32x4*)(sp + 256 * i);
+            }
+#pragma unroll
+            for (int i = 0; i < 8; ++i) v[i] = *(const f32x4*)(Xs + ro + 256 * i) * ALPHA + v[i] * sres;
+        }
+#pragma unroll
+        for (int i = 0; i < 8; ++i) s += (v[i][0] + v[i][1]) + (v[i][2] + v[i][3]);
 #pragma unroll
         for (int o = 32; o >= 1; o >>= 1) s += __shfl_xor(s, o);
         const float mean = s * (1.0f / D);
@@ -413,15 +522,15 @@
 #pragma unroll
         for (int o = 32; o >= 1; o >>= 1) q += __shfl_xor(q, o);
         const float rstd = rsqrtf(q * (1.0f / D) + LN_EPS);
+        const float* gq = g; const float* bq = b; asm volatile("" : "+s"(gq), "+s"(bq));
 #pragma unroll
         for (int i = 0; i < 8; ++i) {
-            const f32x4 o = (v[i] - mean) * rstd * gv[i] + bv[i];
+            const f32x4 o = (v[i] - mean) * rstd * *(const f32x4*)(gq + lane * 4 + 256 * i) + *(const f32x4*)(bq + lane * 4 + 256 * i);
             if (Xo) *(f32x4*)(Xo + (size_t)row * D + lane * 4 + 256 * i) = o;
             if (Xb) { u32x2 w; w.x = cvt_pk_bf16(o[0], o[1]); w.y = cvt_pk_bf16(o[2], o[3]); *(u32x2*)(Xb + (size_t)row * D + lane * 4 + 256 * i) = w; }
         }
     }
 }
-
 
 typedef short bf16x8 __attribute__((ext_vector_type(8)));
 typedef float f32x16 __attribute__((ext_vector_type(16)));
@@ -429,9 +538,9 @@
 constexpr int LRU_CH = 64, LRU_NCHUNK = MT / LRU_CH  , LRU_PCHUNK = MP / LRU_CH  , LRU_CPB = SEQ / LRU_CH  ;
 constexpr int L_XCF = 0, L_XCB = 32768, L_AA = 50176, L_UU = 82944, XCB_PITCH = 272;
 __device__ __forceinline__ void lru_local_unit(const Params& p, PG8_LAS unsigned char* lds, int u) {
-    const int tid = threadIdx.x, lane = tid & 63, wave = tid >> 6;
+    const int tid = fresh_tid(), lane = tid & 63, wave = tid >> 6;
     unsigned char* ws = p.ws;
-    const float* Z = (const float*)(ws + WS_Z);
+    const float* XR = (const float*)(ws + WS_XR);
     const float* state_conv = p.in[5]; const float* state_rnn = p.in[6];
     const float* cw = p.in[13]; const float* cb = p.in[14];
     const float* ba = p.in[16]; const float* bi = p.in[18]; const float* lam = p.in[19];
@@ -446,12 +555,12 @@
             const float w0 = cw[ch], w1 = cw[DRNN + ch], w2 = cw[2 * DRNN + ch], w3 = cw[3 * DRNN + ch], cbv = cb[ch];
             if (ck < LRU_PCHUNK) {
                 const int b = ck / LRU_CPB, t0 = (ck % LRU_CPB) * LRU_CH + rg * 16;
-                const float* zc = Z + (size_t)(b * SEQ) * ZLD + C_XR + ch;
-                float x0 = (t0 - 3 >= 0) ? zc[(size_t)(t0 - 3) * ZLD] : 0.f, x1 = (t0 - 2 >= 0) ? zc[(size_t)(t0 - 2) * ZLD] : 0.f, x2 = (t0 - 1 >= 0) ? zc[(size_t)(t0 - 1) * ZLD] : 0.f;
+                const float* zc = XR + (size_t)(b * SEQ) * DRNN + ch;
+                float x0 = (t0 - 3 >= 0) ? zc[(size_t)(t0 - 3) * DRNN] : 0.f, x1 = (t0 - 2 >= 0) ? zc[(size_t)(t0 - 2) * DRNN] : 0.f, x2 = (t0 - 1 >= 0) ? zc[(size_t)(t0 - 1) * DRNN] : 0.f;
 #pragma unroll
                 for (int i = 0; i < 16; ++i) {
                     const int t = t0 + i, lr = rg * 16 + i;
-                    const float x3 = zc[(size_t)t * ZLD];
+                    const float x3 = zc[(size_t)t * DRNN];
                     const float xc = cbv + w0 * x0 + w1 * x1 + w2 * x2 + w3 * x3;
                     XCF[lr * 128 + c] = xc;
                     *(PG8_LAS bf16_t*)(lds + L_XCB + lr * XCB_PITCH + c * 2) = f2bf(xc);
@@ -464,7 +573,7 @@
                     const int lr = rg * 16 + i, rs = (ck - LRU_PCHUNK) * LRU_CH + lr, bs = rs >> 2, tt = rs & 3;
                     float xv[4];
 #pragma unroll
-                    for (int j = 0; j < 4; ++j) { const int pp = tt + j; xv[j] = (pp < 3) ? state_conv[(size_t)(bs * 3 + pp) * DRNN + ch] : Z[(size_t)(MP + bs * DS + pp - 3) * ZLD + C_XR + ch]; }
+                    for (int j = 0; j < 4; ++j) { const int pp = tt + j; xv[j] = (pp < 3) ? state_conv[(size_t)(bs * 3 + pp) * DRNN + ch] : XR[(size_t)(MP + bs * DS + pp - 3) * DRNN + ch]; }
                     const float xc = cbv + w0 * xv[0] + w1 * xv[1] + w2 * xv[2] + w3 * xv[3];
                     XCF[lr * 128 + c] = xc;
                     *(PG8_LAS bf16_t*)(lds + L_XCB + lr * XCB_PITCH + c * 2) = f2bf(xc);
@@ -501,42 +610,46 @@
             }
         }
         __syncthreads();
-        if (tid < 128) {
-            const int c = tid, ch = nb * 128 + c;
-            if (ck < LRU_PCHUNK) {
-                float h = 0.f, P = 1.f;
-#pragma unroll 8
-                for (int lr = 0; lr < LRU_CH; ++lr) {
-                    const float a = AA[lr * 128 + c], uu = UU[lr * 128 + c];
-                    h = a * h + uu; P *= a;
-                    const size_t g = (size_t)(ck * LRU_CH + lr) * DRNN + ch;
-                    HL[g] = h; PP[g] = P;
-                }
-                SUMA[(size_t)ck * DRNN + ch] = P; SUMH[(size_t)ck * DRNN + ch] = h;
-            } else {
-                float h = 0.f;
-#pragma unroll 8
-                for (int lr = 0; lr < LRU_CH; ++lr) {
-                    const int rs = (ck - LRU_PCHUNK) * LRU_CH + lr, bs = rs >> 2, tt = rs & 3;
-                    if (tt == 0) h = state_rnn[(size_t)bs * DRNN + ch];
-                    const float a = AA[lr * 128 + c], uu = UU[lr * 128 + c];
-                    h = a * h + uu;
-                    const size_t g = (size_t)(ck * LRU_CH + lr) * DRNN + ch;
-                    HL[g] = h; PP[g] = 0.f;
-                    if (tt == 3) out[O_HS + (size_t)bs * DRNN + ch] = h;
-                }
-                SUMA[(size_t)ck * DRNN + ch] = 0.f; SUMH[(size_t)ck * DRNN + ch] = 0.f;
-            }
+        {
+            const int c = tid & 127, sg = tid >> 7, ch = nb * 128 + c;
+            PG8_LAS float* SEG = (PG8_LAS float*)(lds + L_XCF);
+            float hv[16], pv[16];
+            float h = 0.f, P = 1.f;
+            const bool prompt = ck < LRU_PCHUNK;
+#pragma unroll
+            for (int i = 0; i < 16; ++i) {
+                const int lr = sg * 16 + i;
+                const float a = AA[lr * 128 + c], uu = UU[lr * 128 + c];
+                if (!prompt && (i & 3) == 0) { h = state_rnn[(size_t)(((ck - LRU_PCHUNK) * LRU_CH + lr) >> 2) * DRNN + ch]; P = 0.f; }
+                h = a * h + uu; P *= a;
+                hv[i] = h; pv[i] = P;
+            }
+            SEG[(sg * 128 + c) * 2] = P; SEG[(sg * 128 + c) * 2 + 1] = h;
+            __syncthreads();
+            float cin = 0.f, pin = 1.f;
+            if (prompt) {
+#pragma unroll
+                for (int s2 = 0; s2 < 3; ++s2) if (s2 < sg) { const float ps = SEG[(s2 * 128 + c) * 2], hs = SEG[(s2 * 128 + c) * 2 + 1]; cin = ps * cin + hs; pin *= ps; }
+            }
+#pragma unroll
+            for (int i = 0; i < 16; ++i) {
+                const int lr = sg * 16 + i;
+                const size_t g = (size_t)(ck * LRU_CH + lr) * DRNN + ch;
+                const float hf = prompt ? hv[i] + pv[i] * cin : hv[i];
+                HL[g] = hf; PP[g] = prompt ? pv[i] * pin : 0.f;
+                if (!prompt && (i & 3) == 3) out[O_HS + (size_t)(((ck - LRU_PCHUNK) * LRU_CH + lr) >> 2) * DRNN + ch] = hf;
+            }
+            if (sg == 3) { SUMA[(size_t)ck * DRNN + ch] = prompt ? pv[15] * pin : 0.f; SUMH[(size_t)ck * DRNN + ch] = prompt ? hv[15] + pv[15] * cin : 0.f; }
         }
         __syncthreads();
     }
 }
 __device__ __forceinline__ void lru_fixup_unit(const Params& p, int ck) {
-    const int tid = threadIdx.x, ch = tid * 2;
+    const int tid = fresh_tid(), ch = tid * 2;
     unsigned char* ws = p.ws;
-    const float* Z = (const float*)(ws + WS_Z);
+    const float* GG = (const float*)(ws + WS_GG);
     const float* HL = (const float*)(ws + WS_HL); const float* PP = (const float*)(ws + WS_PP); const float* SUMA = (const float*)(ws + WS_SUMA); const float* SUMH = (const float*)(ws + WS_SUMH);
-    bf16_t* CATB = (bf16_t*)(ws + WS_CATB);
+    bf16_t* CATB = (bf16_t*)(ws + WS_CATB); float* PS = (float*)(ws + WS_PS);
     typedef float f32x2 __attribute__((ext_vector_type(2)));
     f32x2 carry = (f32x2){0.f, 0.f};
     const bool prompt = ck < LRU_PCHUNK;
@@ -551,15 +664,15 @@
 #pragma unroll 4
     for (int lr = 0; lr < LRU_CH; ++lr) {
         const size_t grow = (size_t)(ck * LRU_CH + lr);
-        const f32x2 hl = *(const f32x2*)(HL + grow * DRNN + ch), pp = *(const f32x2*)(PP + grow * DRNN + ch), gr = *(const f32x2*)(Z + grow * ZLD + C_GR + ch);
+        const f32x2 hl = *(const f32x2*)(HL + grow * DRNN + ch), pp = *(const f32x2*)(PP + grow * DRNN + ch), gg = *(const f32x2*)(GG + grow * DRNN + ch);
         const f32x2 h = hl + pp * carry;
-        *(unsigned*)(CATB + grow * D + ch) = cvt_pk_bf16(h.x * gelu_tanh(gr.x), h.y * gelu_tanh(gr.y));
+        *(unsigned*)(CATB + grow * D + ch) = cvt_pk_bf16(h.x * gg.x, h.y * gg.y);
         if (prompt && (ck % LRU_CPB) == LRU_CPB - 1 && lr == LRU_CH - 1) *(f32x2*)(p.out + O_HP + (size_t)(ck / LRU_CPB) * DRNN + ch) = h;
     }
 }
 
 
-constexpr int IDX_SPLIT = 3;
+constexpr int IDX_SPLIT = 1;
 constexpr int SCP_LD = 4096, SCS_LDL = 8200;
 __device__ __forceinline__ unsigned fkey(float f) { const unsigned u = __float_as_uint(f); return (u & 0x80000000u) ? ~u : (u | 0x80000000u); }
 __device__ __forceinline__ int mbcnt64(unsigned long long m) { return (int)__builtin_amdgcn_mbcnt_hi((unsigned)(m >> 32), __builtin_amdgcn_mbcnt_lo((unsigned)m, 0u)); }
@@ -580,14 +693,15 @@
 }
 struct IdxQ { bf16x8 hi[4], lo[4]; float w[16]; };
 struct IdxRaw { f32x4 v[8]; };
-__device__ __forceinline__ void idx_load_q(IdxQ& q, const float* Z, int grow0, int lane) {
+struct IdxKey { bf16x8 hi[4], lo[4]; };
+__device__ __forceinline__ void idx_load_q(IdxQ& q, const float* QI, const float* WI, int grow0, int lane) {
     const int rho = lane & 31, kh = lane >> 5, ql = 2 * ((rho >> 2) & 1) + (rho >> 4), head = 4 * ((rho >> 3) & 1) + (rho & 3);
-    const float* src = Z + (size_t)(grow0 + ql) * ZLD + C_QI + head * IDD + kh * 8;
+    const float* src = QI + (size_t)(grow0 + ql) * 512 + head * IDD + kh * 8;
 #pragma unroll
     for (int ks = 0; ks < 4; ++ks) { const f32x4 a = *(const f32x4*)(src + ks * 16), b = *(const f32x4*)(src + ks * 16 + 4); split8(a, b, q.hi[ks], q.lo[ks]); }
 #pragma unroll
     for (int e = 0; e < 2; ++e) {
-        const float* wsrc = Z + (size_t)(grow0 + 2 * kh + e) * ZLD + C_WI;
+        const float* wsrc = WI + (size_t)(grow0 + 2 * kh + e) * 8;
         const f32x4 a = *(const f32x4*)wsrc, b = *(const f32x4*)(wsrc + 4);
 #pragma unroll
         for (int i = 0; i < 4; ++i) { q.w[e * 8 + i] = a[i] * IDX_W_SCALE; q.w[e * 8 + 4 + i] = b[i] * IDX_W_SCALE; }
@@ -595,23 +709,24 @@
 }
 __device__ __forceinline__ void idx_load_raw(IdxRaw& raw, const float* kp) {
 #pragma unroll
+    for (int ks = 0; ks < 4; ++ks) { raw.v[2 * ks] = *(const f32x4*)(kp + ks * 16); raw.v[2 * ks + 1] = *(const f32x4*)(kp + ks * 16 + 4); }
+}
+__device__ __forceinline__ void idx_cvt_key(const IdxRaw& raw, IdxKey& k) {
+#pragma unroll
+    for (int ks = 0; ks < 4; ++ks) split8(raw.v[2 * ks], raw.v[2 * ks + 1], k.hi[ks], k.lo[ks]);
+}
+__device__ __forceinline__ void idx_load_keyb(IdxKey& k, const bf16_t* ph, const bf16_t* pl) {
+#pragma unroll
+    for (int ks = 0; ks < 4; ++ks) { k.hi[ks] = *(const bf16x8*)(ph + ks * 16); if (IDX_SPLIT == 3) k.lo[ks] = *(const bf16x8*)(pl + ks * 16); else k.lo[ks] = k.hi[ks]; }
+}
+__device__ __forceinline__ void idx_tile(const IdxQ& q, const IdxKey& k, float (&s)[2]) {
+    f32x16 acc;
+#pragma unroll
+    for (int i = 0; i < 16; ++i) acc[i] = 0.f;
+#pragma unroll
     for (int ks = 0; ks < 4; ++ks) {
-        raw.v[2 * ks] = (f32x4){0.f, 0.f, 0.f, 0.f}; raw.v[2 * ks + 1] = raw.v[2 * ks];
-        if (kp) { raw.v[2 * ks] = *(const f32x4*)(kp + ks * 16); raw.v[2 * ks + 1] = *(const f32x4*)(kp + ks * 16 + 4); }
-    }
-}
-__device__ __forceinline__ void idx_cvt_key(const IdxRaw& raw, bf16x8 (&khi)[4], bf16x8 (&klo)[4]) {
-#pragma unroll
-    for (int ks = 0; ks < 4; ++ks) split8(raw.v[2 * ks], raw.v[2 * ks + 1], khi[ks], klo[ks]);
-}
-__device__ __forceinline__ void idx_tile(const IdxQ& q, const bf16x8 (&khi)[4], const bf16x8 (&klo)[4], float (&s)[2]) {
-    f32x16 acc;
-#pragma unroll
-    for (int i = 0; i < 16; ++i) acc[i] = 0.f;
-#pragma unroll
-    for (int ks = 0; ks < 4; ++ks) {
-        acc = __builtin_amdgcn_mfma_f32_32x32x16_bf16(q.hi[ks], khi[ks], acc, 0, 0, 0);
-        if (IDX_SPLIT == 3) { acc = __builtin_amdgcn_mfma_f32_32x32x16_bf16(q.hi[ks], klo[ks], acc, 0, 0, 0); acc = __builtin_amdgcn_mfma_f32_32x32x16_bf16(q.lo[ks], khi[ks], acc, 0, 0, 0); }
+        acc = __builtin_amdgcn_mfma_f32_32x32x16_bf16(q.hi[ks], k.hi[ks], acc, 0, 0, 0);
+        if (IDX_SPLIT == 3) { acc = __builtin_amdgcn_mfma_f32_32x32x16_bf16(q.hi[ks], k.lo[ks], acc, 0, 0, 0); acc = __builtin_amdgcn_mfma_f32_32x32x16_bf16(q.lo[ks], k.hi[ks], acc, 0, 0, 0); }
     }
 #pragma unroll
     for (int e = 0; e < 2; ++e) {
@@ -625,7 +740,7 @@
 __device__ __forceinline__ void select_row(const PG8_LAS float* sc, int n, int lane, unsigned long long* bm_row) {
     constexpr int NG = (NJ + 7) / 8;
     unsigned v[NJ];
-    const int nj = (n + 63) >> 6, ng = (nj + 7) >> 3;
+    const int nj = __builtin_amdgcn_readfirstlane((n + 63) >> 6), ng = (nj + 7) >> 3;
     const PG8_LAS float* pl = sc + lane;
 #pragma unroll
     for (int j = 0; j < NJ; ++j) { const unsigned k = fkey(pl[j * 64]); v[j] = (lane < n - j * 64) ? k : 0u; }
@@ -634,25 +749,24 @@
         unsigned prefix = 0u; bool exact = false;
         for (int bit = 31; bit >= 0; --bit) {
             const unsigned cand = prefix | (1u << bit);
-            unsigned c = 0u;
+            int cnt = 0;
 #pragma unroll
             for (int g = 0; g < NG; ++g) if (g < ng) {
 #pragma unroll
-                for (int jj = 0; jj < 8; ++jj) if (g * 8 + jj < NJ) c += (v[g * 8 + jj] >= cand) ? 1u : 0u;
-            }
-            const int cnt = wave_sum_small<7>(c);
+                for (int jj = 0; jj < 8; ++jj) if (g * 8 + jj < NJ) cnt += __popcll(__ballot(v[g * 8 + jj] >= cand));
+            }
             if (cnt >= TOPK) prefix = cand;
             if (cnt == TOPK) { exact = true; break; }
         }
         T = prefix;
         if (!exact) {
-            unsigned c = 0u;
+            int cgt = 0;
 #pragma unroll
             for (int g = 0; g < NG; ++g) if (g < ng) {
 #pragma unroll
-                for (int jj = 0; jj < 8; ++jj) if (g * 8 + jj < NJ) c += (v[g * 8 + jj] > T) ? 1u : 0u;
-            }
-            need = TOPK - wave_sum_small<7>(c);
+                for (int jj = 0; jj < 8; ++jj) if (g * 8 + jj < NJ) cgt += __popcll(__ballot(v[g * 8 + jj] > T));
+            }
+            need = TOPK - cgt;
         }
     }
     int base_eq = 0; unsigned long long mymask = 0ull;
@@ -669,7 +783,7 @@
 }
 __device__ __forceinline__ void select_row_wg(const PG8_LAS float* sc, int n, PG8_LAS int* sel, volatile PG8_LAS int* red) {
     constexpr int NC = 17;
-    const int lane = threadIdx.x & 63, wave = __builtin_amdgcn_readfirstlane(threadIdx.x >> 6);
+    const int tid_ = fresh_tid(), lane = tid_ & 63, wave = __builtin_amdgcn_readfirstlane(tid_ >> 6);
     unsigned v[NC];
     const PG8_LAS float* pl = sc + wave * NC * 64 + lane;
     const int nrem = n - wave * NC * 64;
@@ -678,10 +792,9 @@
     unsigned prefix = 0u; bool exact = false; int it = 0;
     for (int bit = 31; bit >= 0; --bit, ++it) {
         const unsigned cand = prefix | (1u << bit);
-        unsigned c = 0u;
-#pragma unroll
-        for (int j = 0; j < NC; ++j) c += (v[j] >= cand) ? 1u : 0u;
-        const int wc = wave_sum_small<5>(c);
+        int wc = 0;
+#pragma unroll
+        for (int j = 0; j < NC; ++j) wc += __popcll(__ballot(v[j] >= cand));
         if (lane == 0) red[(it & 1) * 8 + wave] = wc;
         __syncthreads();
         int cnt = 0;
@@ -716,70 +829,53 @@
     __syncthreads();
 }
 __device__ __forceinline__ void idx_sample_score_unit(const Params& p, int bs, int pg8) {
-    const int lane = threadIdx.x & 63, wave = __builtin_amdgcn_readfirstlane(threadIdx.x >> 6), r = lane & 31, kh = lane >> 5;
-    const float* Z = (const float*)(p.ws + WS_Z); float* SCS = (float*)(p.ws + WS_SCS);
+    const int tid_ = fresh_tid(), lane = tid_ & 63, wave = __builtin_amdgcn_readfirstlane(tid_ >> 6), r = lane & 31, kh = lane >> 5;
+    unsigned char* ws = p.ws;
+    const float* QI = (const float*)(ws + WS_QI); const float* WI = (const float*)(ws + WS_WI); float* SCS = (float*)(ws + WS_SCS);
+    const bf16_t* KIH = (const bf16_t*)(ws + WS_KIH); const bf16_t* KIL = (const bf16_t*)(ws + WS_KIL);
     const float* cache_ki = p.in[4]; const int* page_table = (const int*)p.in[7];
-    IdxQ q; idx_load_q(q, Z, MP + bs * DS, lane);
+    IdxQ q; idx_load_q(q, QI, WI, MP + bs * DS, lane);
     const int pg = pg8 * 8 + wave, phys = page_table[bs * NPAGES + pg];
     const float* pbase = cache_ki + (size_t)phys * PAGE * IDD + (size_t)r * IDD + kh * 8;
     float* out0 = SCS + (size_t)(bs * DS + 2 * kh) * SCS_LD;
     IdxRaw raw; idx_load_raw(raw, pbase);
-    bf16x8 khi[4], klo[4];
+    IdxKey k;
 #pragma unroll
     for (int tt = 0; tt < 4; ++tt) {
-        idx_cvt_key(raw, khi, klo);
+        idx_cvt_key(raw, k);
         if (tt < 3) idx_load_raw(raw, pbase + (size_t)(tt + 1) * 32 * IDD);
-        float s[2]; idx_tile(q, khi, klo, s);
+        float s[2]; idx_tile(q, k, s);
         const int col = pg * PAGE + tt * 32 + r;
         out0[col] = s[0]; out0[SCS_LD + col] = s[1];
     }
     if (pg8 == 0 && wave == 0) {
-        idx_load_raw(raw, r < DS ? Z + (size_t)(MP + bs * DS + r) * ZLD + C_KI + kh * 8 : nullptr);
-        idx_cvt_key(raw, khi, klo);
-        float s[2]; idx_tile(q, khi, klo, s);
+        const size_t kr = (size_t)(MP + bs * DS + (r & 3)) * IDD + kh * 8;
+        idx_load_keyb(k, KIH + kr, KIL + kr);
+        float s[2]; idx_tile(q, k, s);
         if (r < DS) { out0[NPAST + r] = s[0]; out0[SCS_LD + NPAST + r] = s[1]; }
     }
 }
-__device__ __forceinline__ void idx_prompt_unit(const Params& p, PG8_LAS unsigned char* lds, int s) {
-    const int lane = threadIdx.x & 63, wave = __builtin_amdgcn_readfirstlane(threadIdx.x >> 6), r = lane & 31, kh = lane >> 5;
-    const float* Z = (const float*)(p.ws + WS_Z); unsigned long long* BM = (unsigned long long*)(p.ws + WS_BM);
+__device__ __forceinline__ void idx_prompt_unit(const Params& p, PG8_LAS unsigned char* lds, int s, bool do_select = true) {
+    const int tid_ = fresh_tid(), lane = tid_ & 63, wave = __builtin_amdgcn_readfirstlane(tid_ >> 6), r = lane & 31, kh = lane >> 5;
+    unsigned char* ws = p.ws;
+    const float* QI = (const float*)(ws + WS_QI); const float* WI = (const float*)(ws + WS_WI); unsigned long long* BM = (unsigned long long*)(ws + WS_BM);
+    const bf16_t* KIH = (const bf16_t*)(ws + WS_KIH); const bf16_t* KIL = (const bf16_t*)(ws + WS_KIL);
     PG8_LAS float* sc = (PG8_LAS float*)lds;
     const int b = s & 1, q0 = (s >> 1) * 8, grow0 = b * SEQ + q0, ntile = (q0 + 8 + 31) >> 5;
-    IdxQ qa, qb; idx_load_q(qa, Z, grow0, lane); idx_load_q(qb, Z, grow0 + 4, lane);
-    const float* kbase = Z + (size_t)(b * SEQ + r) * ZLD + C_KI + kh * 8;
-    IdxRaw raw;
-    if (wave < ntile) idx_load_raw(raw, kbase + (size_t)wave * 32 * ZLD);
-    bf16x8 khi[4], klo[4];
+    IdxQ qa, qb; idx_load_q(qa, QI, WI, grow0, lane); idx_load_q(qb, QI, WI, grow0 + 4, lane);
+    const size_t kbase = (size_t)(b * SEQ + r) * IDD + kh * 8;
+    IdxKey kn;
+    if (wave < ntile) idx_load_keyb(kn, KIH + kbase + (size_t)wave * 32 * IDD, KIL + kbase + (size_t)wave * 32 * IDD);
     for (int t = wave; t < ntile; t += NWAVES) {
-        idx_cvt_key(raw, khi, klo);
-        if (t + NWAVES < ntile) idx_load_raw(raw, kbase + (size_t)(t + NWAVES) * 32 * ZLD);
-        float sa[2], sb[2]; idx_tile(qa, khi, klo, sa); idx_tile(qb, khi, klo, sb);
+        const IdxKey k = kn;
+        if (t + NWAVES < ntile) idx_load_keyb(kn, KIH + kbase + (size_t)(t + NWAVES) * 32 * IDD, KIL + kbase + (size_t)(t + NWAVES) * 32 * IDD);
+        float sa[2], sb[2]; idx_tile(qa, k, sa); idx_tile(qb, k, sb);
         const int col = t * 32 + r;
         sc[(2 * kh) * SCP_LD + col] = sa[0]; sc[(2 * kh + 1) * SCP_LD + col] = sa[1];
         sc[(4 + 2 * kh) * SCP_LD + col] = sb[0]; sc[(5 + 2 * kh) * SCP_LD + col] = sb[1];
     }
     __syncthreads();
-    select_row<64>(sc + wave * SCP_LD, q0 + wave + 1, lane, BM + (size_t)(grow0 + wave) * 64);
-}
-__device__ __forceinline__ void copy_kv_phase(const Params& p) {
-    const float* Z = (const float*)(p.ws + WS_Z); float* out = p.out;
-    bf16_t* QBb = (bf16_t*)(p.ws + WS_QB); bf16_t* KBb = (bf16_t*)(p.ws + WS_KB); bf16_t* VBb = (bf16_t*)(p.ws + WS_VB);
-    for (size_t i = (size_t)blockIdx.x * NTHREADS + threadIdx.x; i < (size_t)MP * 512; i += (size_t)gridDim.x * NTHREADS) {
-        const int row = (int)(i >> 9), c4 = (int)(i & 511);
-        const f32x4 v = *(const f32x4*)(Z + (size_t)row * ZLD + C_Q + c4 * 4);
-        u32x2 w; w.x = cvt_pk_bf16(v[0], v[1]); w.y = cvt_pk_bf16(v[2], v[3]);
-        if (c4 < 256) *(u32x2*)(QBb + (size_t)row * 1024 + c4 * 4) = w;
-        else if (c4 < 384) *(u32x2*)(KBb + (size_t)row * 512 + (c4 - 256) * 4) = w;
-        else *(u32x2*)(VBb + (size_t)row * 512 + (c4 - 384) * 4) = w;
-    }
-    for (size_t i = (size_t)blockIdx.x * NTHREADS + threadIdx.x; i < (size_t)MT * 272; i += (size_t)gridDim.x * NTHREADS) {
-        const int row = (int)(i / 272), c4 = (int)(i % 272);
-        const float* z = Z + (size_t)row * ZLD;
-        const bool pr = row < MP; const int rr = pr ? row : row - MP;
-        if (c4 < 128) *(f32x4*)(out + (pr ? O_KP : O_KS) + (size_t)rr * 512 + c4 * 4) = *(const f32x4*)(z + C_K + c4 * 4);
-        else if (c4 < 256) *(f32x4*)(out + (pr ? O_VP : O_VS) + (size_t)rr * 512 + (c4 - 128) * 4) = *(const f32x4*)(z + C_V + (c4 - 128) * 4);
-        else *(f32x4*)(out + (pr ? O_KIP : O_KIS) + (size_t)rr * 64 + (c4 - 256) * 4) = *(const f32x4*)(z + C_KI + (c4 - 256) * 4);
-    }
+    if (do_select) select_row<64>(sc + wave * SCP_LD, q0 + wave + 1, lane, BM + (size_t)(grow0 + wave) * 64);
 }
 __device__ __forceinline__ unsigned wq_next(unsigned* ctr, PG8_LAS unsigned char* lds) {
     volatile PG8_LAS unsigned* slot = (volatile PG8_LAS unsigned*)(lds + LDS_MISC + 64);
@@ -791,11 +887,11 @@
 
 constexpr int G_SC = 0, G_SEL = 32800, G_RED = 33824, G_QS = 34304, G_PS = 38400, G_KP = 46592, G_VP = 48640, G_OP = 50688;
 __device__ __forceinline__ void sample_row_unit(const Params& p, PG8_LAS unsigned char* lds, int rs) {
-    const int tid = threadIdx.x, lane = tid & 63, wave = tid >> 6;
+    const int tid = fresh_tid(), lane = tid & 63, wave = tid >> 6;
     unsigned char* ws = p.ws;
-    const float* Z = (const float*)(ws + WS_Z); const float* SCS = (const float*)(ws + WS_SCS);
+    const bf16_t* QB = (const bf16_t*)(ws + WS_QB); const float* SCS = (const float*)(ws + WS_SCS);
     const float* cache_k = p.in[2]; const float* cache_v = p.in[3]; const int* page_table = (const int*)p.in[7];
-    bf16_t* CATB = (bf16_t*)(ws + WS_CATB);
+    bf16_t* CATB = (bf16_t*)(ws + WS_CATB); float* PS = (float*)(ws + WS_PS);
     const int row = MP + rs, b = rs / DS, n = NPAST + (rs % DS) + 1;
     PG8_LAS float* sc = (PG8_LAS float*)(lds + G_SC);
     PG8_LAS int* sel = (PG8_LAS int*)(lds + G_SEL);
@@ -805,14 +901,14 @@
     PG8_LAS unsigned long long* vps = (PG8_LAS unsigned long long*)(lds + G_VP);
     PG8_LAS float* op = (PG8_LAS float*)(lds + G_OP);
     for (int e = tid; e < SCS_LDL; e += NTHREADS) sc[e] = SCS[(size_t)rs * SCS_LD + e];
-    { const float* z = Z + (size_t)row * ZLD; qs[tid] = z[C_Q + tid]; qs[tid + 512] = z[C_Q + 512 + tid]; }
+    { const bf16_t* z = QB + (size_t)row * 1024; qs[tid] = __uint_as_float((unsigned)z[tid] << 16); qs[tid + 512] = __uint_as_float((unsigned)z[tid + 512] << 16); }
     __syncthreads();
     select_row_wg(sc, n, sel, (volatile PG8_LAS int*)(lds + G_RED));
     if (tid < TOPK) {
         const int idx = sel[tid];
         const float* kp; const float* vp;
         if (idx < NPAST) { const size_t prow = (size_t)page_table[b * NPAGES + idx / PAGE] * PAGE + (idx % PAGE); kp = cache_k + prow * 512; vp = cache_v + prow * 512; }
-        else { const size_t zr = (size_t)(MP + b * DS + idx - NPAST); kp = Z + zr * ZLD + C_K; vp = Z + zr * ZLD + C_V; }
+        else { const size_t zr = (size_t)(b * DS + idx - NPAST); kp = p.out + O_KS + zr * 512; vp = p.out + O_VS + zr * 512; }
         kps[tid] = (unsigned long long)kp; vps[tid] = (unsigned long long)vp;
     }
     __syncthreads();
@@ -871,11 +967,11 @@
 __device__ __forceinline__ float xhalf_max(float x) { const auto sw = __builtin_amdgcn_permlane32_swap(__float_as_uint(x), __float_as_uint(x), false, false); return fmaxf(__uint_as_float(sw[0]), __uint_as_float(sw[1])); }
 __device__ __forceinline__ float xhalf_sum(float x) { const auto sw = __builtin_amdgcn_permlane32_swap(__float_as_uint(x), __float_as_uint(x), false, false); return __uint_as_float(sw[0]) + __uint_as_float(sw[1]); }
 __device__ __forceinline__ void attn_dense_unit(const Params& p, PG8_LAS unsigned char* lds, int b, int n, int qb) {
-    const int tid = threadIdx.x, lane = tid & 63, wave = __builtin_amdgcn_readfirstlane(tid >> 6), r = lane & 31, kh = lane >> 5;
+    const int tid = fresh_tid(), lane = tid & 63, wave = __builtin_amdgcn_readfirstlane(tid >> 6), r = lane & 31, kh = lane >> 5;
     unsigned char* ws = p.ws;
     const bf16_t* QB = (const bf16_t*)(ws + WS_QB); const bf16_t* KB = (const bf16_t*)(ws + WS_KB); const bf16_t* VB = (const bf16_t*)(ws + WS_VB);
     const unsigned long long* BM = (const unsigned long long*)(ws + WS_BM);
-    bf16_t* CATB = (bf16_t*)(ws + WS_CATB);
+    bf16_t* CATB = (bf16_t*)(ws + WS_CATB); float* PS = (float*)(ws + WS_PS);
     const int q = qb * 128 + wave * 16 + (r & 15), head = 2 * n + (r >> 4);
     const size_t qrow = (size_t)b * SEQ + q;
     bf16x8 qf[8];
@@ -986,16 +1082,14 @@
     }
 }
 __device__ __forceinline__ void mid1_phase(const Params& p, PG8_LAS unsigned char* lds) {
-    unsigned* ctr = (unsigned*)(p.ws + WS_CTR) + 64;
-    constexpr unsigned NA = DB * 8, NB_ = MP / 8, NC_ = LRU_NCHUNK * 8;
-    for (;;) {
-        const unsigned idx = wq_next(ctr, lds);
-        if (idx >= NA + NB_ + NC_) break;
-        if (idx < NA) idx_sample_score_unit(p, (int)(idx >> 3), (int)(idx & 7));
-        else if (idx < NA + NB_) idx_prompt_unit(p, lds, (int)(NB_ - 1 - (idx - NA)));
-        else lru_local_unit(p, lds, (int)(idx - NA - NB_));
-    }
-    copy_kv_phase(p);
+    const int G = gridDim.x, c = blockIdx.x;
+    constexpr int NA = DB * 8, NB_ = MP / 8, NC_ = LRU_NCHUNK * 8;
+    for (int u = c; u < NA; u += G) idx_sample_score_unit(p, u >> 3, u & 7);
+    for (int i = 0; i * G < NB_; ++i) { const int sidx = i * G + ((i & 1) ? G - 1 - c : c); __syncthreads(); if (sidx < NB_) idx_prompt_unit(p, lds, NB_ - 1 - sidx); }
+    if (MID_DUP == 2 || MID_DUP == 5) for (int i = 0; i * G < NB_; ++i) { const int sidx = i * G + ((i & 1) ? G - 1 - c : c); __syncthreads(); if (sidx < NB_) idx_prompt_unit(p, lds, NB_ - 1 - sidx, MID_DUP == 2); }
+    __syncthreads();
+    for (int rep = 0; rep < (MID_DUP == 3 ? 2 : 1); ++rep)
+        for (int u = c; u < NC_; u += G) lru_local_unit(p, lds, u);
 }
 
 __device__ __forceinline__ void prep_phase(const Params& p, PG8_LAS unsigned char* lds) {
@@ -1026,28 +1120,28 @@
     bf16_t* Wgu1 = (bf16_t*)(ws + WS_WGU1); bf16_t* Wd1 = (bf16_t*)(ws + WS_WD1); bf16_t* Win = (bf16_t*)(ws + WS_WIN); bf16_t* Wout = (bf16_t*)(ws + WS_WOUT);
     bf16_t* Wgu2 = (bf16_t*)(ws + WS_WGU2); bf16_t* Wd2 = (bf16_t*)(ws + WS_WD2);
     bf16_t* XB = (bf16_t*)(ws + WS_XB); bf16_t* H = (bf16_t*)(ws + WS_H); float* T = (float*)(ws + WS_T); float* X1 = (float*)(ws + WS_X1); float* X2 = (float*)(ws + WS_X2);
-    float* Z = (float*)(ws + WS_Z); bf16_t* CATB = (bf16_t*)(ws + WS_CATB);
+    bf16_t* CATB = (bf16_t*)(ws + WS_CATB); float* PS = (float*)(ws + WS_PS);
 #define IN(k) (lo <= (k) && (k) < hi)
     if (IN(0)) { prep_phase(p, lds); if (REP_T > 1) { __syncthreads(); prep_phase(p, lds); } }
     SEAM(0);
     if (IN(1)) {
-        pg8::Gemm g{XB, Wgu1, MPAD, 2 * DFF, D}; pg8::StaticOrder S; S.init(MPAD, 2 * DFF, G, (int)blockIdx.x);
+        pg8::Gemm g{XB, Wgu1, MPAD, 2 * DFF, D}; pg8::StaticOrder S; S.init(MPAD, 2 * DFF, G, (int)blockIdx.x, D);
         EpiSwiGLU E{H};
         pg8::gemm_phase<EpiSwiGLU, pg8::StaticOrder, true, true>(lds, g, S, E); if (REP_G > 1) { pg8::gemm_phase<EpiSwiGLU, pg8::StaticOrder, true, true>(lds, g, S, E); }
     }
     SEAM(1);
     if (IN(2)) {
-        pg8::Gemm g{H, Wd1, MPAD, D, DFF}; pg8::StaticOrder S; S.init(MPAD, D, G, (int)blockIdx.x);
-        EpiResid E{p.in[0], p.in[1], T, 0.5f};
-        pg8::gemm_phase<EpiResid, pg8::StaticOrder, true, true>(lds, g, S, E); if (REP_G > 1) { pg8::gemm_phase<EpiResid, pg8::StaticOrder, true, true>(lds, g, S, E); }
+        pg8::Gemm g{H, Wd1, MPAD, D, DFF}; SplitOrder S; S.init(D, DFF, G, (int)blockIdx.x);
+        EpiResidSplit E{p.in[0], T, PS, 0.5f};
+        pg8::gemm_phase<EpiResidSplit, SplitOrder, true, true>(lds, g, S, E); if (REP_G > 1) { pg8::gemm_phase<EpiResidSplit, SplitOrder, true, true>(lds, g, S, E); }
     }
     SEAM(2);
-    if (IN(3)) { ln_phase(T, p.in[8], p.in[9], X1, XB); if (REP_T > 1) ln_phase(T, p.in[8], p.in[9], X1, XB); }
+    if (IN(3)) { ln_phase(T, p.in[8], p.in[9], X1, XB, PS, DFF / 256, p.in[1], 0.5f); if (REP_T > 1) ln_phase(T, p.in[8], p.in[9], X1, XB, PS, DFF / 256, p.in[1], 0.5f); }
     SEAM(3);
     if (IN(4)) {
-        pg8::Gemm g{XB, Win, MPAD, DINP, D}; pg8::StaticOrder S; S.init(MPAD, DINP, G, (int)blockIdx.x);
-        EpiF32 E{Z, ZLD};
-        pg8::gemm_phase<EpiF32, pg8::StaticOrder, true, true>(lds, g, S, E); if (REP_G > 1) { pg8::gemm_phase<EpiF32, pg8::StaticOrder, true, true>(lds, g, S, E); }
+        pg8::Gemm g{XB, Win, MPAD, DINP, D}; pg8::StaticOrder S; S.init(MPAD, DINP, G, (int)blockIdx.x, D);
+        EpiWin E{(float*)(ws + WS_XR), (float*)(ws + WS_GG), (bf16_t*)(ws + WS_QB), (bf16_t*)(ws + WS_KB), (bf16_t*)(ws + WS_VB), (float*)(ws + WS_QI), (bf16_t*)(ws + WS_KIH), (bf16_t*)(ws + WS_KIL), (float*)(ws + WS_WI), p.out};
+        pg8::gemm_phase<EpiWin, pg8::StaticOrder, true, true>(lds, g, S, E); if (REP_G > 1) { pg8::gemm_phase<EpiWin, pg8::StaticOrder, true, true>(lds, g, S, E); }
     }
     SEAM(4);
     if (IN(5)) mid1_phase(p, lds);
@@ -1055,26 +1149,26 @@
     if (IN(6)) attn_phase(p, lds);
     SEAM(6);
     if (IN(7)) {
-        pg8::Gemm g{CATB, Wout, MPAD, D, D}; pg8::StaticOrder S; S.init(MPAD, D, G, (int)blockIdx.x);
-        EpiResid E{X1, X1 + (size_t)MP * D, T, 1.0f};
-        pg8::gemm_phase<EpiResid, pg8::StaticOrder, true, true>(lds, g, S, E); if (REP_G > 1) { pg8::gemm_phase<EpiResid, pg8::StaticOrder, true, true>(lds, g, S, E); }
+        pg8::Gemm g{CATB, Wout, MPAD, D, D}; SplitOrder S; S.init(D, D, G, (int)blockIdx.x);
+        EpiResidSplit E{X1, T, PS, 1.0f};
+        pg8::gemm_phase<EpiResidSplit, SplitOrder, true, true>(lds, g, S, E); if (REP_G > 1) { pg8::gemm_phase<EpiResidSplit, SplitOrder, true, true>(lds, g, S, E); }
     }
     SEAM(7);
-    if (IN(8)) { ln_phase(T, p.in[21], p.in[22], X2, XB); if (REP_T > 1) ln_phase(T, p.in[21], p.in[22], X2, XB); }
+    if (IN(8)) { ln_phase(T, p.in[21], p.in[22], X2, XB, PS, D / 256, X1 + (size_t)MP * D, 1.0f); if (REP_T > 1) ln_phase(T, p.in[21], p.in[22], X2, XB, PS, D / 256, X1 + (size_t)MP * D, 1.0f); }
     SEAM(8);
     if (IN(9)) {
-        pg8::Gemm g{XB, Wgu2, MPAD, 2 * DFF, D}; pg8::StaticOrder S; S.init(MPAD, 2 * DFF, G, (int)blockIdx.x);
+        pg8::Gemm g{XB, Wgu2, MPAD, 2 * DFF, D}; pg8::StaticOrder S; S.init(MPAD, 2 * DFF, G, (int)blockIdx.x, D);
         EpiSwiGLU E{H};
         pg8::gemm_phase<EpiSwiGLU, pg8::StaticOrder, true, true>(lds, g, S, E); if (REP_G > 1) { pg8::gemm_phase<EpiSwiGLU, pg8::StaticOrder, true, true>(lds, g, S, E); }
     }
     SEAM(9);
     if (IN(10)) {
-        pg8::Gemm g{H, Wd2, MPAD, D, DFF}; pg8::StaticOrder S; S.init(MPAD, D, G, (int)blockIdx.x);
-        EpiResid E{X2, X2 + (size_t)MP * D, T, 0.5f};
-        pg8::gemm_phase<EpiResid, pg8::StaticOrder, true, true>(lds, g, S, E); if (REP_G > 1) { pg8::gemm_phase<EpiResid, pg8::StaticOrder, true, true>(lds, g, S, E); }
+        pg8::Gemm g{H, Wd2, MPAD, D, DFF}; SplitOrder S; S.init(D, DFF, G, (int)blockIdx.x);
+        EpiResidSplit E{X2, T, PS, 0.5f};
+        pg8::gemm_phase<EpiResidSplit, SplitOrder, true, true>(lds, g, S, E); if (REP_G > 1) { pg8::gemm_phase<EpiResidSplit, SplitOrder, true, true>(lds, g, S, E); }
     }
     SEAM(10);
-    if (IN(11)) { ln_phase(T, p.in[25], p.in[26], p.out + O_YP, nullptr); if (REP_T > 1) ln_phase(T, p.in[25], p.in[26], p.out + O_YP, nullptr); }
+    if (IN(11)) { ln_phase(T, p.in[25], p.in[26], p.out + O_YP, nullptr, PS, DFF / 256, X2 + (size_t)MP * D, 0.5f); if (REP_T > 1) ln_phase(T, p.in[25], p.in[26], p.out + O_YP, nullptr, PS, DFF / 256, X2 + (size_t)MP * D, 0.5f); }
 #undef IN
 #undef SEAM
 }
@@ -1084,7 +1178,7 @@
 extern "C" void kernel_launch(void* const* d_in, const int* in_sizes, int n_in, void* d_out, int out_size, void* d_ws, size_t ws_size, hipStream_t stream) {
     static int grid = 0;
     if (grid == 0) {
-        if (n_in != 27 || ws_size < WS_END) { grid = -1; return; }
+        if (n_in != 27 || ws_size < WS_END2) { grid = -1; return; }
         int dev = 0, cus = 0;
         if (hipGetDevice(&dev) != hipSuccess || hipDeviceGetAttribute(&cus, hipDeviceAttributeMultiprocessorCount, dev) != hipSuccess) { grid = -1; return; }
         if (hipFuncSetAttribute((const void*)mk_fwd, hipFuncAttributeMaxDynamicSharedMemorySize, LDS_BYTES) != hipSuccess) { grid = -1; return; }
```

New measurement: 1.912 ms. 12.5% less time.
